# Kernel optimization log

Measured on AMD Instinct MI355X. Metric: run time of the kernel, lower is better.

Reference implementation:

```python
"""One inference step of a hybrid diffusion / flow-matching backbone (interleaved short-conv / chunked-gMLP / MLA trunk, context as an un-noised prefix).

Inputs:
  x_prompt  (BATCH, SEQ, D_MODEL)          context tokens of new requests (group i)
  x_sample  (DEC_BATCH, DEC_SEQ, D_MODEL)  noisy latent tokens, flattened GRID_W-wide grid (group ii)
  cache_ckv (DEC_BATCH, N_MLA_LAYERS, PAST_LEN, KV_RANK)  cached normalised compressed context KV latents
  cache_kpe (DEC_BATCH, N_MLA_LAYERS, PAST_LEN, QK_ROPE)  cached decoupled context keys (un-rotated: context has no position)
  c         (DEC_BATCH, D_MODEL)  conditioning vectors of the latent requests
  c_ctx     (D_MODEL,)            learned constant conditioning vector of context tokens
  followed by the weights.
Output tuple (y_prompt, y_sample, new_ckv, new_kpe):
  y_prompt (BATCH, SEQ, D_MODEL)
  y_sample (DEC_BATCH, DEC_SEQ, D_MODEL)
  new_ckv  (BATCH, N_MLA_LAYERS, SEQ, KV_RANK)
  new_kpe  (BATCH, N_MLA_LAYERS, SEQ, QK_ROPE)
Layer i uses token mixer i % 3 (0: short gated conv, 1: chunked gMLP, 2: multi-head latent attention), followed by a squared-ReLU MLP.
"""
import jax, jax.numpy as jnp
from jax import lax

D_MODEL = 2048
BATCH = 32
SEQ = 256
DEPTH = 4
DEC_BATCH = 4
DEC_SEQ = 2048
PAST_LEN = 512

GRID_W = 64
N_MIXERS = 3
N_CONV_LAYERS = (DEPTH + 2) // 3
N_GMLP_LAYERS = (DEPTH + 1) // 3
N_MLA_LAYERS = DEPTH // 3
CONV_WIDTH = 3
CHUNK = 128
GMLP_WIDTH = D_MODEL
GMLP_GROUPS = 16
GMLP_GROUP_DIM = GMLP_WIDTH // GMLP_GROUPS
N_HEADS = 16
QK_NOPE = 128
QK_ROPE = 64
V_DIM = 128
Q_RANK = 512
KV_RANK = 512
ROPE_THETA = 10000.0
D_FF = 4 * D_MODEL
N_MOD = 6
EPS = 1e-6
Q_BLOCK = 128


def rms_norm(x, g):
    x32 = x.astype(jnp.float32)
    y = x32 * lax.rsqrt(jnp.mean(x32 * x32, axis=-1, keepdims=True) + EPS)
    return (y * g.astype(jnp.float32)).astype(x.dtype)


def modulate(h, shift, scale):
    return h * (1 + scale) + shift


def short_conv_mixer(h, w_in, w_conv, w_out):
    L = h.shape[1]
    bg, cg, hv = jnp.split(h @ w_in, 3, axis=-1)
    pad = CONV_WIDTH // 2
    zp = jnp.pad(cg * hv, ((0, 0), (pad, CONV_WIDTH - 1 - pad), (0, 0)))
    conv = sum(zp[:, k:k + L] * w_conv[k] for k in range(CONV_WIDTH))
    return (bg * conv) @ w_out


def chunk_gmlp_mixer(h, w_in, g_v, w_s, b_s, w_out):
    Bn, L, _ = h.shape
    u, v = jnp.split(h @ w_in, 2, axis=-1)
    v = rms_norm(v, g_v).reshape(Bn, L // CHUNK, CHUNK, GMLP_GROUPS, GMLP_GROUP_DIM)
    v = jnp.einsum('gpq,bnqgd->bnpgd', w_s, v) + b_s.T[:, :, None]
    return (u * v.reshape(Bn, L, GMLP_WIDTH)) @ w_out


def rope_tables(L):
    n_rows = L // GRID_W
    rows = jnp.broadcast_to(jnp.arange(n_rows)[:, None], (n_rows, GRID_W)).reshape(-1)
    cols = jnp.broadcast_to(jnp.arange(GRID_W)[None, :], (n_rows, GRID_W)).reshape(-1)
    nf = QK_ROPE // 4
    inv = 1.0 / (ROPE_THETA ** (jnp.arange(nf, dtype=jnp.float32) / nf))
    ang_r = rows.astype(jnp.float32)[:, None] * inv
    ang_c = cols.astype(jnp.float32)[:, None] * inv
    return (jnp.cos(ang_r), jnp.sin(ang_r), jnp.cos(ang_c), jnp.sin(ang_c))


def rotate(x, cos, sin):
    x1, x2 = jnp.split(x, 2, axis=-1)
    return jnp.concatenate([x1 * cos - x2 * sin, x1 * sin + x2 * cos], axis=-1)


def apply_rope_2d(x, tables):
    cr, sr, cc, sc = [t.reshape((t.shape[0],) + (1,) * (x.ndim - 3) + (t.shape[1],)).astype(x.dtype) for t in tables]
    xr, xc = jnp.split(x, 2, axis=-1)
    return jnp.concatenate([rotate(xr, cr, sr), rotate(xc, cc, sc)], axis=-1)


def mla_project(h, w_q_a, g_q, w_q_b, w_kv_a, g_kv):
    Bn, L, _ = h.shape
    q = (rms_norm(h @ w_q_a, g_q) @ w_q_b).reshape(Bn, L, N_HEADS, QK_NOPE + QK_ROPE)
    kv = h @ w_kv_a
    ckv = rms_norm(kv[..., :KV_RANK], g_kv)
    kpe = kv[..., KV_RANK:]
    return q[..., :QK_NOPE], q[..., QK_NOPE:], ckv, kpe


def mla_attend(q_nope, q_pe, ckv, kpe, w_kv_b, w_o):
    Bn, Lq = q_nope.shape[:2]
    Lk = ckv.shape[1]
    kv = (ckv @ w_kv_b).reshape(Bn, Lk, N_HEADS, QK_NOPE + V_DIM)
    k_nope, v = kv[..., :QK_NOPE], kv[..., QK_NOPE:]
    nb = Lq // Q_BLOCK
    scale = (QK_NOPE + QK_ROPE) ** -0.5

    def to_blocks(t):
        return jnp.moveaxis(t.reshape((Bn, nb, Q_BLOCK) + t.shape[2:]), 1, 0)

    def block(args):
        qn, qp = args
        s = jnp.einsum('bqhd,bkhd->bhqk', qn, k_nope) + jnp.einsum('bqhr,bkr->bhqk', qp, kpe)
        p = jax.nn.softmax(s.astype(jnp.float32) * scale, axis=-1).astype(v.dtype)
        return jnp.einsum('bhqk,bkhd->bqhd', p, v)

    o = lax.map(block, (to_blocks(q_nope), to_blocks(q_pe)))
    o = jnp.moveaxis(o, 0, 1).reshape(Bn, Lq, N_HEADS * V_DIM)
    return o @ w_o


def sq_relu_mlp(h, w1, w2):
    return jnp.square(jax.nn.relu(h @ w1)) @ w2


def setup_inputs(seed: int = 0) -> dict:
    key = jax.random.key(seed)
    ks = iter(jax.random.split(key, 32))

    def nrm(shape, scale=1.0):
        return jax.random.normal(next(ks), shape, jnp.float32) * scale

    D = D_MODEL
    return {
        'x_prompt': nrm((BATCH, SEQ, D)),
        'x_sample': nrm((DEC_BATCH, DEC_SEQ, D)),
        'cache_ckv': nrm((DEC_BATCH, N_MLA_LAYERS, PAST_LEN, KV_RANK)),
        'cache_kpe': nrm((DEC_BATCH, N_MLA_LAYERS, PAST_LEN, QK_ROPE)),
        'c': nrm((DEC_BATCH, D)),
        'c_ctx': nrm((D,)),
        'ada_w': nrm((DEPTH, D, N_MOD * D), 0.5 * D ** -0.5),
        'ada_b': nrm((DEPTH, N_MOD * D), 0.02),
        'norm1': 1.0 + nrm((DEPTH, D), 0.02),
        'norm2': 1.0 + nrm((DEPTH, D), 0.02),
        'conv_w_in': nrm((N_CONV_LAYERS, D, 3 * D), D ** -0.5),
        'conv_w': nrm((N_CONV_LAYERS, CONV_WIDTH, D), 0.5),
        'conv_w_out': nrm((N_CONV_LAYERS, D, D), D ** -0.5),
        'gmlp_w_in': nrm((N_GMLP_LAYERS, D, 2 * GMLP_WIDTH), D ** -0.5),
        'gmlp_g_v': 1.0 + nrm((N_GMLP_LAYERS, GMLP_WIDTH), 0.02),
        'gmlp_w_s': nrm((N_GMLP_LAYERS, GMLP_GROUPS, CHUNK, CHUNK), CHUNK ** -0.5),
        'gmlp_b_s': 1.0 + nrm((N_GMLP_LAYERS, GMLP_GROUPS, CHUNK), 0.1),
        'gmlp_w_out': nrm((N_GMLP_LAYERS, GMLP_WIDTH, D), GMLP_WIDTH ** -0.5),
        'mla_w_q_a': nrm((N_MLA_LAYERS, D, Q_RANK), D ** -0.5),
        'mla_g_q': 1.0 + nrm((N_MLA_LAYERS, Q_RANK), 0.02),
        'mla_w_q_b': nrm((N_MLA_LAYERS, Q_RANK, N_HEADS * (QK_NOPE + QK_ROPE)), Q_RANK ** -0.5),
        'mla_w_kv_a': nrm((N_MLA_LAYERS, D, KV_RANK + QK_ROPE), D ** -0.5),
        'mla_g_kv': 1.0 + nrm((N_MLA_LAYERS, KV_RANK), 0.02),
        'mla_w_kv_b': nrm((N_MLA_LAYERS, KV_RANK, N_HEADS * (QK_NOPE + V_DIM)), KV_RANK ** -0.5),
        'mla_w_o': nrm((N_MLA_LAYERS, N_HEADS * V_DIM, D), (N_HEADS * V_DIM) ** -0.5),
        'mlp_w1': nrm((DEPTH, D, D_FF), D ** -0.5),
        'mlp_w2': nrm((DEPTH, D_FF, D), 0.7 * D_FF ** -0.5),
        'final_norm': 1.0 + nrm((D,), 0.02),
    }


def reference(x_prompt, x_sample, cache_ckv, cache_kpe, c, c_ctx, ada_w, ada_b, norm1, norm2,
              conv_w_in, conv_w, conv_w_out, gmlp_w_in, gmlp_g_v, gmlp_w_s, gmlp_b_s, gmlp_w_out,
              mla_w_q_a, mla_g_q, mla_w_q_b, mla_w_kv_a, mla_g_kv, mla_w_kv_b, mla_w_o,
              mlp_w1, mlp_w2, final_norm):
    rope = rope_tables(x_sample.shape[1])
    xp, xs = x_prompt, x_sample
    new_ckv, new_kpe = [], []
    for i in range(DEPTH):
        mod_p = (jax.nn.silu(c_ctx) @ ada_w[i] + ada_b[i])[None, None, :]
        mod_s = (jax.nn.silu(c) @ ada_w[i] + ada_b[i])[:, None, :]
        sh1p, sc1p, g1p, sh2p, sc2p, g2p = jnp.split(mod_p, N_MOD, axis=-1)
        sh1s, sc1s, g1s, sh2s, sc2s, g2s = jnp.split(mod_s, N_MOD, axis=-1)
        hp = modulate(rms_norm(xp, norm1[i]), sh1p, sc1p)
        hs = modulate(rms_norm(xs, norm1[i]), sh1s, sc1s)
        kind, j = i % N_MIXERS, i // N_MIXERS
        if kind == 0:
            yp = short_conv_mixer(hp, conv_w_in[j], conv_w[j], conv_w_out[j])
            ys = short_conv_mixer(hs, conv_w_in[j], conv_w[j], conv_w_out[j])
        elif kind == 1:
            yp = chunk_gmlp_mixer(hp, gmlp_w_in[j], gmlp_g_v[j], gmlp_w_s[j], gmlp_b_s[j], gmlp_w_out[j])
            ys = chunk_gmlp_mixer(hs, gmlp_w_in[j], gmlp_g_v[j], gmlp_w_s[j], gmlp_b_s[j], gmlp_w_out[j])
        else:
            qn_p, qp_p, ckv_p, kpe_p = mla_project(hp, mla_w_q_a[j], mla_g_q[j], mla_w_q_b[j], mla_w_kv_a[j], mla_g_kv[j])
            yp = mla_attend(qn_p, qp_p, ckv_p, kpe_p, mla_w_kv_b[j], mla_w_o[j])
            new_ckv.append(ckv_p)
            new_kpe.append(kpe_p)
            qn_s, qp_s, ckv_s, kpe_s = mla_project(hs, mla_w_q_a[j], mla_g_q[j], mla_w_q_b[j], mla_w_kv_a[j], mla_g_kv[j])
            qp_s = apply_rope_2d(qp_s, rope)
            kpe_s = apply_rope_2d(kpe_s, rope)
            ckv_all = jnp.concatenate([cache_ckv[:, j], ckv_s], axis=1)
            kpe_all = jnp.concatenate([cache_kpe[:, j], kpe_s], axis=1)
            ys = mla_attend(qn_s, qp_s, ckv_all, kpe_all, mla_w_kv_b[j], mla_w_o[j])
        xp = xp + g1p * yp
        xs = xs + g1s * ys
        hp = modulate(rms_norm(xp, norm2[i]), sh2p, sc2p)
        hs = modulate(rms_norm(xs, norm2[i]), sh2s, sc2s)
        xp = xp + g2p * sq_relu_mlp(hp, mlp_w1[i], mlp_w2[i])
        xs = xs + g2s * sq_relu_mlp(hs, mlp_w1[i], mlp_w2[i])
    y_prompt = rms_norm(xp, final_norm)
    y_sample = rms_norm(xs, final_norm)
    return (y_prompt, y_sample, jnp.stack(new_ckv, axis=1), jnp.stack(new_kpe, axis=1))
```

## Files before the change

### kernel.hip

```cpp
#include <hip/hip_runtime.h>
#include <cstdio>
#include <cstdint>
namespace pg8 {
#define PG8_LAS __attribute__((address_space(3)))
typedef unsigned short bf16_t;
typedef short bf16x8 __attribute__((ext_vector_type(8)));
typedef float f32x4 __attribute__((ext_vector_type(4)));
typedef unsigned u32x4 __attribute__((ext_vector_type(4)));
constexpr int BM = 256, BK = 64, HALF = 128, HTB = HALF * BK * 2  , STAGE_BYTES = 8 * HTB, NXCD = 8, WGM = 8;

__host__ __device__ __forceinline__ int lds_byte(int r, int c) { const int st = (r >> 4) * 2 + (c >> 5), rr = r & 15, cc = c & 31, ob = rr * 64 + cc * 2; return st * 1024 + (ob ^ (((ob >> 9) & 1) << 5)); }
__host__ __device__ __forceinline__ void stage_rc(int b, int& R, int& C) { const int st = b / 1024, sb = b % 1024, swz = sb ^ (((sb >> 9) & 1) << 5); R = (st >> 1) * 16 + swz / 64; C = (st & 1) * 32 + (swz % 64) / 2; }
__host__ __device__ __forceinline__ int perm32(int rho) { const int n = rho >> 4, i = rho & 15; return 8 * (i >> 2) + 4 * n + (i & 3); }

struct Unit { int pm, pn; };
struct Gemm { const bf16_t* A; const bf16_t* Bt; int M, N, K, krep; };

struct StaticOrder {
    int nM, nN, nwg, G, c;
    __host__ __device__ void init(int M, int N, int G_, int c_) { nM = M / BM; nN = N / BM; nwg = nM * nN; G = G_; c = c_; }
    __host__ __device__ bool next(int i, Unit& u) const {
        const long L = (long)i * G + c; if (L >= nwg) return false;
        int wgid = (int)L; { const int q = nwg / NXCD, r = nwg % NXCD, xcd = wgid % NXCD, off = wgid / NXCD; wgid = (xcd < r ? xcd * (q + 1) : r * (q + 1) + (xcd - r) * q) + off; }
        const int nig = WGM * nN, gid = wgid / nig, fm = gid * WGM, gsz = (nM - fm) < WGM ? (nM - fm) : WGM;
        u.pm = fm + ((wgid % nig) % gsz); u.pn = (wgid % nig) / gsz; return true;
    }
    __device__ __forceinline__ void a_ready(const Unit&) const {}
    __device__ __forceinline__ void done(const Unit&) const {}
};
__device__ __forceinline__ unsigned cvt_pk_bf16(float lo, float hi) { unsigned r; asm volatile("v_cvt_pk_bf16_f32 %0, %1, %2" : "=v"(r) : "v"(lo), "v"(hi)); return r; }
__device__ __forceinline__ int cond_of_tile(int pm) { return pm < 32 ? 0 : 1 + ((pm - 32) >> 3); }

struct EpiBf16 {
    static constexpr bool PERM = true, AFTER_DRAIN = false;
    bf16_t* O; int ldc; int act; float scale;
    __device__ __forceinline__ void operator()(const f32x4 (&acc)[2][2][4][2], const Unit& u, int wr, int wc, int fr, int fq) const {
        const int row0 = u.pm * BM + wr * 64 + fr, col0 = u.pn * BM + wc * 32 + 8 * fq;
        const f32x4 z4 = (f32x4){0.f, 0.f, 0.f, 0.f};
#pragma unroll
        for (int ai = 0; ai < 2; ++ai)
#pragma unroll
            for (int m = 0; m < 4; ++m) { bf16_t* rowp = O + (size_t)(row0 + ai * HALF + m * 16) * ldc + col0;
#pragma unroll
                for (int bj = 0; bj < 2; ++bj) { f32x4 v0 = acc[ai][bj][m][0] * scale, v1 = acc[ai][bj][m][1] * scale;
                    if (act) { v0 = __builtin_elementwise_max(v0, z4); v1 = __builtin_elementwise_max(v1, z4); v0 = v0 * v0; v1 = v1 * v1; }
                    u32x4 w; w.x = cvt_pk_bf16(v0[0], v0[1]); w.y = cvt_pk_bf16(v0[2], v0[3]); w.z = cvt_pk_bf16(v1[0], v1[1]); w.w = cvt_pk_bf16(v1[2], v1[3]);
                    *(u32x4*)(rowp + bj * HALF) = w; } }
    }
};
struct EpiRes {
    static constexpr bool PERM = true, AFTER_DRAIN = false;
    bf16_t* X; const float* gate; int ldx; int gstride; float scale;
    __device__ __forceinline__ void operator()(const f32x4 (&acc)[2][2][4][2], const Unit& u, int wr, int wc, int fr, int fq) const {
        const float* g = gate + (size_t)cond_of_tile(u.pm) * gstride;
        const int row0 = u.pm * BM + wr * 64 + fr, col0 = u.pn * BM + wc * 32 + 8 * fq;
        f32x4 gv[2][2];
#pragma unroll
        for (int bj = 0; bj < 2; ++bj)
#pragma unroll
            for (int n = 0; n < 2; ++n) gv[bj][n] = *(const f32x4*)(g + col0 + bj * HALF + 4 * n) * scale;
#pragma unroll
        for (int ai = 0; ai < 2; ++ai) {
            u32x4 old[4][2];
#pragma unroll
            for (int m = 0; m < 4; ++m)
#pragma unroll
                for (int bj = 0; bj < 2; ++bj) old[m][bj] = *(const u32x4*)(X + (size_t)(row0 + ai * HALF + m * 16) * ldx + col0 + bj * HALF);
#pragma unroll
            for (int m = 0; m < 4; ++m) { bf16_t* rowp = X + (size_t)(row0 + ai * HALF + m * 16) * ldx + col0;
#pragma unroll
                for (int bj = 0; bj < 2; ++bj) { const u32x4 o = old[m][bj]; const f32x4 a0 = acc[ai][bj][m][0], a1 = acc[ai][bj][m][1]; const f32x4 g0 = gv[bj][0], g1 = gv[bj][1];
                    u32x4 w;
                    w.x = cvt_pk_bf16(__uint_as_float(o.x << 16) + g0[0] * a0[0], __uint_as_float(o.x & 0xffff0000u) + g0[1] * a0[1]);
                    w.y = cvt_pk_bf16(__uint_as_float(o.y << 16) + g0[2] * a0[2], __uint_as_float(o.y & 0xffff0000u) + g0[3] * a0[3]);
                    w.z = cvt_pk_bf16(__uint_as_float(o.z << 16) + g1[0] * a1[0], __uint_as_float(o.z & 0xffff0000u) + g1[1] * a1[1]);
                    w.w = cvt_pk_bf16(__uint_as_float(o.w << 16) + g1[2] * a1[2], __uint_as_float(o.w & 0xffff0000u) + g1[3] * a1[3]);
                    *(u32x4*)(rowp + bj * HALF) = w; } }
            asm volatile("" ::: "memory"); }
    }
};

template <class Epi, class Sched, bool ALIGN_EPI = false, bool SP2 = false>
__device__ __forceinline__ void gemm_phase(PG8_LAS unsigned char* lds, const Gemm g, const Sched& S, const Epi& E) {
    int tid_l = threadIdx.x; asm volatile("" : "+v"(tid_l));
    const int tid = tid_l, wid = __builtin_amdgcn_readfirstlane(tid >> 6), lane = tid & 63, wr = wid >> 2, wc = wid & 3, fr = lane & 15, fq = lane >> 4;
    const int K = g.K, nt = K / BK, ntt = nt * g.krep;
    unsigned voffA[2], voffB[2];
#pragma unroll
    for (int i = 0; i < 2; ++i) { int R, C; stage_rc(tid * 16 + i * 8192, R, C); const int Rb = Epi::PERM ? ((R & ~31) + perm32(R & 31)) : R;
        voffA[i] = (unsigned)(R * K + C) * 2u; voffB[i] = (unsigned)(Rb * K + C) * 2u; }
    const size_t kstep = (size_t)(BK * 2);
    const size_t hstep = (size_t)HALF * K * 2;
    const size_t tstep = 2 * hstep;
    const unsigned ldsw = (unsigned)wid * 1024u;
    const int aoff = lds_byte(wr * 64 + fr, fq * 8), boff = lds_byte(wc * 32 + fr, fq * 8);
#define PG8_SA(b, h) (((b) * 2 + (h)) * HTB)
#define PG8_SB(b, h) ((4 + (b) * 2 + (h)) * HTB)
#define PG8_STAGE(bufoff, gbase, voff) do { _Pragma("unroll") for (int _i = 0; _i < 2; ++_i) \
        __builtin_amdgcn_global_load_lds((const unsigned*)((const char*)(gbase) + (voff)[_i]), (PG8_LAS unsigned*)(lds + (bufoff) + ldsw + _i * 8192), 16, 0, 0); } while (0)
#define PG8_LDA(dst, b, h) do { _Pragma("unroll") for (int m = 0; m < 4; ++m) _Pragma("unroll") for (int k = 0; k < 2; ++k) dst[m][k] = *(const PG8_LAS bf16x8*)(lds + PG8_SA(b, h) + aoff + m * 2048 + k * 1024); } while (0)
#define PG8_LDB(dst, b, h) do { _Pragma("unroll") for (int n = 0; n < 2; ++n) _Pragma("unroll") for (int k = 0; k < 2; ++k) dst[n][k] = *(const PG8_LAS bf16x8*)(lds + PG8_SB(b, h) + boff + n * 2048 + k * 1024); } while (0)
#define PG8_MMA(ai, bj, At, Bt) do { __builtin_amdgcn_s_setprio(1); _Pragma("unroll") for (int m = 0; m < 4; ++m) _Pragma("unroll") for (int n = 0; n < 2; ++n) _Pragma("unroll") for (int k = 0; k < 2; ++k) \
        acc[ai][bj][m][n] = __builtin_amdgcn_mfma_f32_16x16x32_bf16(Bt[n][k], At[m][k], acc[ai][bj][m][n], 0, 0, 0); __builtin_amdgcn_s_setprio(0); } while (0)
#define PG8_WAIT_V(n) asm volatile("s_waitcnt vmcnt(" #n ")" ::: "memory")
#define PG8_WAIT_L(n) asm volatile("s_waitcnt lgkmcnt(" #n ")" ::: "memory")
#define PG8_BAR __builtin_amdgcn_s_barrier()
#define PG8_SCHED __builtin_amdgcn_sched_barrier(0)
    Unit cur, nxt; int ui = 0;
    if (!S.next(0, cur)) return;
    f32x4 acc[2][2][4][2];
#pragma unroll
    for (int a = 0; a < 2; ++a)
#pragma unroll
        for (int b = 0; b < 2; ++b)
#pragma unroll
            for (int m = 0; m < 4; ++m)
#pragma unroll
                for (int n = 0; n < 2; ++n) acc[a][b][m][n] = (f32x4){0.f, 0.f, 0.f, 0.f};
    bf16x8 At[4][2], B0[2][2], B1[2][2];
    const char* cA = (const char*)g.A + (size_t)cur.pm * tstep; const char* cB = (const char*)g.Bt + (size_t)cur.pn * tstep;
    S.a_ready(cur);
    if constexpr (SP2) {
        PG8_STAGE(PG8_SB(0, 0), cB, voffB); PG8_STAGE(PG8_SB(0, 1), cB + hstep, voffB); PG8_STAGE(PG8_SA(0, 0), cA, voffA); PG8_STAGE(PG8_SA(0, 1), cA + hstep, voffA);
        if (wr == 1) PG8_BAR;
        PG8_WAIT_V(2); PG8_BAR;
        PG8_STAGE(PG8_SB(1, 0), cB + kstep, voffB); PG8_STAGE(PG8_SA(1, 0), cA + kstep, voffA); PG8_STAGE(PG8_SB(1, 1), cB + hstep + kstep, voffB);
        PG8_WAIT_V(6); PG8_BAR;
    } else {
        PG8_STAGE(PG8_SB(0, 0), cB, voffB); PG8_STAGE(PG8_SA(0, 0), cA, voffA); PG8_STAGE(PG8_SB(0, 1), cB + hstep, voffB); PG8_STAGE(PG8_SA(0, 1), cA + hstep, voffA);
        if (wr == 1) PG8_BAR;
        PG8_WAIT_V(4); PG8_BAR;
        PG8_STAGE(PG8_SB(1, 0), cB + kstep, voffB); PG8_STAGE(PG8_SA(1, 0), cA + kstep, voffA); PG8_STAGE(PG8_SB(1, 1), cB + hstep + kstep, voffB);
        PG8_WAIT_V(6); PG8_BAR;
    }
    for (;;) {
        const bool has_next = S.next(ui + 1, nxt);
        const char* nA = has_next ? (const char*)g.A + (size_t)nxt.pm * tstep : cA; const char* nB = has_next ? (const char*)g.Bt + (size_t)nxt.pn * tstep : cB;
        for (int t = 0, tm = 0; t < ntt; t += 2, tm = (tm + 2 == nt ? 0 : tm + 2)) {
            const bool last = (t == ntt - 2); const int tm2 = (tm + 2 == nt) ? 0 : tm + 2;
            const char* a1 = cA + (size_t)(tm + 1) * kstep;
            const char* a2 = last ? nA : cA + (size_t)tm2 * kstep; const char* b2 = last ? nB : cB + (size_t)tm2 * kstep;
            const char* a3 = a2 + kstep; const char* b3 = b2 + kstep;
            if (last && has_next) S.a_ready(nxt);
            if constexpr (SP2) {
            PG8_LDB(B0, 0, 0); PG8_LDB(B1, 0, 1); PG8_SCHED; PG8_LDA(At, 0, 0); PG8_STAGE(PG8_SA(1, 1), a1 + hstep, voffA);
            PG8_WAIT_V(8); PG8_WAIT_L(0); PG8_BAR; PG8_MMA(0, 0, At, B0); PG8_MMA(0, 1, At, B1); PG8_BAR; PG8_SCHED;
            PG8_LDA(At, 0, 1); PG8_STAGE(PG8_SB(0, 0), b2, voffB); PG8_STAGE(PG8_SB(0, 1), b2 + hstep, voffB); PG8_STAGE(PG8_SA(0, 0), a2, voffA);
            PG8_WAIT_V(8); PG8_WAIT_L(0); PG8_BAR; PG8_MMA(1, 0, At, B0); PG8_MMA(1, 1, At, B1); PG8_BAR; PG8_SCHED;
            PG8_LDB(B0, 1, 0); PG8_LDB(B1, 1, 1); PG8_SCHED; PG8_LDA(At, 1, 0); PG8_STAGE(PG8_SA(0, 1), a2 + hstep, voffA);
            PG8_WAIT_V(8); PG8_WAIT_L(0); PG8_BAR; PG8_MMA(0, 0, At, B0); PG8_MMA(0, 1, At, B1); PG8_BAR; PG8_SCHED;
            PG8_LDA(At, 1, 1); PG8_STAGE(PG8_SB(1, 0), b3, voffB); PG8_STAGE(PG8_SB(1, 1), b3 + hstep, voffB); PG8_STAGE(PG8_SA(1, 0), a3, voffA);
            PG8_WAIT_V(8); PG8_WAIT_L(0); PG8_BAR; PG8_MMA(1, 0, At, B0); PG8_MMA(1, 1, At, B1); PG8_BAR; PG8_SCHED;
            } else {
            PG8_LDB(B0, 0, 0); PG8_SCHED; PG8_LDA(At, 0, 0); PG8_STAGE(PG8_SA(1, 1), a1 + hstep, voffA);
            PG8_WAIT_L(8); PG8_BAR; PG8_WAIT_L(0); PG8_MMA(0, 0, At, B0); PG8_BAR; PG8_SCHED;
            PG8_LDB(B1, 0, 1); PG8_STAGE(PG8_SB(0, 0), b2, voffB);
            PG8_BAR; PG8_WAIT_L(0); PG8_MMA(0, 1, At, B1); PG8_BAR;
            PG8_LDA(At, 0, 1); PG8_STAGE(PG8_SA(0, 0), a2, voffA);
            PG8_BAR; PG8_WAIT_L(0); PG8_MMA(1, 0, At, B0); PG8_BAR; PG8_SCHED;
            PG8_STAGE(PG8_SB(0, 1), b2 + hstep, voffB);
            PG8_WAIT_V(6); PG8_BAR; PG8_MMA(1, 1, At, B1); PG8_BAR;
            PG8_LDB(B0, 1, 0); PG8_SCHED; PG8_LDA(At, 1, 0); PG8_STAGE(PG8_SA(0, 1), a2 + hstep, voffA);
            PG8_WAIT_L(8); PG8_BAR; PG8_WAIT_L(0); PG8_MMA(0, 0, At, B0); PG8_BAR; PG8_SCHED;
            PG8_LDB(B1, 1, 1); PG8_STAGE(PG8_SB(1, 0), b3, voffB);
            PG8_BAR; PG8_WAIT_L(0); PG8_MMA(0, 1, At, B1); PG8_BAR;
            PG8_LDA(At, 1, 1); PG8_STAGE(PG8_SA(1, 0), a3, voffA);
            PG8_BAR; PG8_WAIT_L(0); PG8_MMA(1, 0, At, B0); PG8_BAR; PG8_SCHED;
            PG8_STAGE(PG8_SB(1, 1), b3 + hstep, voffB);
            PG8_WAIT_V(6); PG8_BAR; PG8_MMA(1, 1, At, B1); PG8_BAR;
            }
        }
        if constexpr (ALIGN_EPI) { if (wr == 0) PG8_BAR; }
        if constexpr (!Epi::AFTER_DRAIN) { E(acc, cur, wr, wc, fr, fq); S.done(cur); }
        if (!has_next) break;
#pragma unroll
        for (int a = 0; a < 2; ++a)
#pragma unroll
            for (int b = 0; b < 2; ++b)
#pragma unroll
                for (int m = 0; m < 4; ++m)
#pragma unroll
                    for (int n = 0; n < 2; ++n) acc[a][b][m][n] = (f32x4){0.f, 0.f, 0.f, 0.f};
        cur = nxt; cA = nA; cB = nB; ++ui;
        if constexpr (ALIGN_EPI) { if (wr == 1) PG8_BAR; }
    }
    PG8_WAIT_V(0);
    if constexpr (!ALIGN_EPI) { if (wr == 0) PG8_BAR; }
    PG8_BAR;
    if constexpr (Epi::AFTER_DRAIN) { E.fused(acc, cur, wr, wc, fr, fq, lds, wid, lane); S.done(cur); }
#undef PG8_SA
#undef PG8_SB
#undef PG8_STAGE
#undef PG8_LDA
#undef PG8_LDB
#undef PG8_MMA
#undef PG8_WAIT_V
#undef PG8_WAIT_L
#undef PG8_BAR
#undef PG8_SCHED
}
}
namespace att {
#define ATT_LAS __attribute__((address_space(3)))
typedef unsigned short bf16_t;
using bf16x8 = __attribute__((ext_vector_type(8))) short;
using s16x4  = __attribute__((ext_vector_type(4))) short;
using f32x16 = __attribute__((ext_vector_type(16))) float;
using f32x4  = __attribute__((ext_vector_type(4))) float;
using u32x4  = __attribute__((ext_vector_type(4))) unsigned;
constexpr int NW = 8, QBLK = 32, KVBLK = 64;
constexpr int LDQ = 3072, LDKV = 4096, LDO = 2048, LDKPE = 64;
constexpr float SCALE = 0.07216878364870322f;
constexpr float THR = 8.f;
constexpr int SHM_V = KVBLK * 128 * 2, SHM_K = KVBLK * 192 * 2;
constexpr int OFF_V = 0, OFF_K = 2 * SHM_V, OFF_WS = OFF_K + 2 * SHM_K, LDS_BYTES = OFF_WS + NW * 64 * 4;
#define ATT_KSWZ(row, colB) ((row) * 384 + ((colB) ^ (((row) & 7) << 4)))
#define ATT_SBAR() __builtin_amdgcn_sched_barrier(0)
__device__ __forceinline__ int crow(int r, int hi) { return (r & 3) + 8 * (r >> 2) + 4 * hi; }
__device__ __forceinline__ unsigned cvtpk(float lo, float hi) { unsigned r; asm volatile("v_cvt_pk_bf16_f32 %0, %1, %2" : "=v"(r) : "v"(lo), "v"(hi)); return r; }
__device__ __forceinline__ float bf2f(short s) { return __uint_as_float(((unsigned)(unsigned short)s) << 16); }

__device__ __forceinline__ void partialSM(f32x16& p0, f32x16& p1, float& m_reg, float& mn, float& alpha) {
  constexpr float C = SCALE * 1.4426950408889634f;
  float pmax = p0[0];
#pragma unroll
  for (int r = 1; r < 16; ++r) pmax = fmaxf(pmax, p0[r]);
#pragma unroll
  for (int r = 0; r < 16; ++r) pmax = fmaxf(pmax, p1[r]);
  { auto rr = __builtin_amdgcn_permlane32_swap(__float_as_uint(pmax), __float_as_uint(pmax), false, false);
    pmax = fmaxf(__uint_as_float(rr[0]), __uint_as_float(rr[1])); }
  if (__builtin_expect(__all(pmax - m_reg <= THR / SCALE), 1)) { mn = m_reg; alpha = 1.f; }
  else { mn = fmaxf(m_reg, pmax); alpha = __builtin_amdgcn_exp2f((m_reg - mn) * C); m_reg = mn; }
  float mnC = -mn * C;
#pragma unroll
  for (int r = 0; r < 16; ++r) p0[r] = fmaf(p0[r], C, mnC);
#pragma unroll
  for (int r = 0; r < 16; ++r) p1[r] = fmaf(p1[r], C, mnC);
#pragma unroll
  for (int r = 0; r < 16; ++r) p0[r] = __builtin_amdgcn_exp2f(p0[r]);
}
__device__ __forceinline__ void finishSM(f32x16& p0, f32x16& p1, float alpha, float& l_reg, bf16x8& pa0, bf16x8& pa1, bf16x8& pa2, bf16x8& pa3) {
#pragma unroll
  for (int r = 0; r < 16; ++r) p1[r] = __builtin_amdgcn_exp2f(p1[r]);
  float ps = 0;
#pragma unroll
  for (int r = 0; r < 16; ++r) ps += p0[r];
#pragma unroll
  for (int r = 0; r < 16; ++r) ps += p1[r];
  { auto rr = __builtin_amdgcn_permlane32_swap(__float_as_uint(ps), __float_as_uint(ps), false, false);
    ps = __uint_as_float(rr[0]) + __uint_as_float(rr[1]); }
  l_reg = l_reg * alpha + ps;
#define ATT_PK4(P, BASE, OUT) do { unsigned a0 = cvtpk(P[BASE + 0], P[BASE + 1]), a1 = cvtpk(P[BASE + 2], P[BASE + 3]);   \
    unsigned b0 = cvtpk(P[BASE + 4], P[BASE + 5]), b1 = cvtpk(P[BASE + 6], P[BASE + 7]);                              \
    auto r0 = __builtin_amdgcn_permlane32_swap(a0, b0, false, false); auto r1 = __builtin_amdgcn_permlane32_swap(a1, b1, false, false); \
    u32x4 w = {r0[0], r1[0], r0[1], r1[1]}; OUT = __builtin_bit_cast(bf16x8, w); } while (0)
  ATT_PK4(p0, 0, pa0); ATT_PK4(p0, 8, pa1); ATT_PK4(p1, 0, pa2); ATT_PK4(p1, 8, pa3);
#undef ATT_PK4
}
__device__ __forceinline__ void qkt(f32x16& p0, f32x16& p1, const ATT_LAS char* Ks, const bf16x8 (&qr)[12], int r32, int hi) {
  p0 = f32x16{}; p1 = f32x16{};
#pragma unroll
  for (int d0 = 0; d0 < 12; ++d0) { const int cb = (d0 * 16 + hi * 8) * 2;
    const bf16x8 b0 = *reinterpret_cast<const ATT_LAS bf16x8*>(Ks + ATT_KSWZ(r32, cb));
    const bf16x8 b1 = *reinterpret_cast<const ATT_LAS bf16x8*>(Ks + ATT_KSWZ(32 + r32, cb));
    p0 = __builtin_amdgcn_mfma_f32_32x32x16_bf16(b0, qr[d0], p0, 0, 0, 0);
    p1 = __builtin_amdgcn_mfma_f32_32x32x16_bf16(b1, qr[d0], p1, 0, 0, 0); }
}
__device__ __forceinline__ int v_st(int k, int c) { const int kk = (k & ~0xC) | ((k & 4) << 1) | ((k & 8) >> 1); return ((kk >> 3) * 4 + (c >> 5)) * 512 + ((kk & 7) * 32 + (c & 31)) * 2; }
__device__ __forceinline__ int v_rd_base(int lane) { return ((lane & 3) << 3) | (((lane >> 2) & 3) << 6) | (((lane >> 4) & 1) << 5) | (((lane >> 5) & 1) << 8); }
constexpr int v_rd_off(int d0, int ks, int half) { return d0 * 512 + ks * 4096 + half * 2048; }
template <int OFF> __device__ __forceinline__ s16x4 tr_read(int vb) {
  s16x4 r; asm volatile("ds_read_b64_tr_b16 %0, %1 offset:%2" : "=&v"(r) : "v"(vb), "i"(OFF) : "memory"); return r;
}
template <int D0> __device__ __forceinline__ void pv_one(f32x16& od, int vb, bf16x8 pa0, bf16x8 pa1, bf16x8 pa2, bf16x8 pa3) {
  const s16x4 l0 = tr_read<v_rd_off(D0, 0, 0)>(vb), h0 = tr_read<v_rd_off(D0, 0, 1)>(vb), l1 = tr_read<v_rd_off(D0, 1, 0)>(vb), h1 = tr_read<v_rd_off(D0, 1, 1)>(vb);
  const s16x4 l2 = tr_read<v_rd_off(D0, 2, 0)>(vb), h2 = tr_read<v_rd_off(D0, 2, 1)>(vb), l3 = tr_read<v_rd_off(D0, 3, 0)>(vb), h3 = tr_read<v_rd_off(D0, 3, 1)>(vb);
  asm volatile("s_waitcnt lgkmcnt(0)" ::: "memory"); ATT_SBAR();
#define ATT_PK(L, H) (bf16x8){L[0], L[1], L[2], L[3], H[0], H[1], H[2], H[3]}
  od = __builtin_amdgcn_mfma_f32_32x32x16_bf16(pa0, ATT_PK(l0, h0), od, 0, 0, 0);
  od = __builtin_amdgcn_mfma_f32_32x32x16_bf16(pa1, ATT_PK(l1, h1), od, 0, 0, 0);
  od = __builtin_amdgcn_mfma_f32_32x32x16_bf16(pa2, ATT_PK(l2, h2), od, 0, 0, 0);
  od = __builtin_amdgcn_mfma_f32_32x32x16_bf16(pa3, ATT_PK(l3, h3), od, 0, 0, 0);
#undef ATT_PK
}

__device__ __forceinline__ void attn_unit(ATT_LAS unsigned char* lds, const bf16_t* __restrict__ Q, const bf16_t* __restrict__ KV, const bf16_t* __restrict__ KPE,
                                          bf16_t* __restrict__ O, int nkeys, int rope, int t0, const float* __restrict__ ROPE) {
  int tid_l = threadIdx.x; asm volatile("" : "+v"(tid_l));
  const int tid = tid_l, wid = tid >> 6, lane = tid & 63, r32 = lane & 31, hi = lane >> 5;
  ATT_LAS char* V_lds = (ATT_LAS char*)lds + OFF_V; ATT_LAS char* K_lds = (ATT_LAS char*)lds + OFF_K;
  ATT_LAS float* wsf = (ATT_LAS float*)((ATT_LAS char*)lds + OFF_WS) + wid * 64; ATT_LAS float* li_l = wsf; ATT_LAS float* al_l = wsf + 32;
  float m_reg = -1e30f, l_reg = 0.f; f32x16 o[4] = {}; bf16x8 qr[12];
  const bf16_t* Qw = Q + (size_t)(wid * QBLK + r32) * LDQ + hi * 8;
#pragma unroll
  for (int d0 = 0; d0 < 12; ++d0) qr[d0] = *reinterpret_cast<const bf16x8*>(Qw + d0 * 16);
  if (rope) {
    const int t = t0 + wid * QBLK + r32;
#pragma unroll
    for (int hf = 0; hf < 2; ++hf) {
      const int pos = hf ? (t & 63) : (t >> 6);
      const f32x4* tp = reinterpret_cast<const f32x4*>(ROPE + (size_t)(pos * 16 + hi * 8) * 2);
      const bf16x8 a = qr[8 + 2 * hf], b = qr[9 + 2 * hf]; u32x4 na, nb;
#pragma unroll
      for (int q = 0; q < 4; ++q) { const f32x4 cs = tp[q];
        const float x1a = bf2f(a[2 * q]), x2a = bf2f(b[2 * q]), x1b = bf2f(a[2 * q + 1]), x2b = bf2f(b[2 * q + 1]);
        na[q] = cvtpk(x1a * cs[0] - x2a * cs[1], x1b * cs[2] - x2b * cs[3]);
        nb[q] = cvtpk(x1a * cs[1] + x2a * cs[0], x1b * cs[3] + x2b * cs[2]); }
      qr[8 + 2 * hf] = __builtin_bit_cast(bf16x8, na); qr[9 + 2 * hf] = __builtin_bit_cast(bf16x8, nb);
    }
  }
  const int sr = tid >> 4, sc = (tid & 15) * 8, vst0 = v_st(sr, sc), vst1 = v_st(32 + sr, sc), kr = tid >> 3, kc = (tid & 7) * 8;
  const int vb0 = (int)(unsigned)(size_t)V_lds + v_rd_base(lane);
  bf16x8 vs0, vs1, ks0, ks1, kp0;
#define ATT_SLOAD(k0) do { const bf16_t* kvp = KV + (size_t)((k0) + sr) * LDKV + sc; \
    ks0 = *reinterpret_cast<const bf16x8*>(kvp); ks1 = *reinterpret_cast<const bf16x8*>(kvp + (size_t)32 * LDKV); \
    vs0 = *reinterpret_cast<const bf16x8*>(kvp + 128); vs1 = *reinterpret_cast<const bf16x8*>(kvp + (size_t)32 * LDKV + 128); \
    kp0 = *reinterpret_cast<const bf16x8*>(KPE + (size_t)((k0) + kr) * LDKPE + kc); } while (0)
#define ATT_SWRITE(b) do { *reinterpret_cast<ATT_LAS bf16x8*>(V_lds + (b) * SHM_V + vst0) = vs0; *reinterpret_cast<ATT_LAS bf16x8*>(V_lds + (b) * SHM_V + vst1) = vs1; \
    *reinterpret_cast<ATT_LAS bf16x8*>(K_lds + (b) * SHM_K + ATT_KSWZ(sr, sc * 2)) = ks0; *reinterpret_cast<ATT_LAS bf16x8*>(K_lds + (b) * SHM_K + ATT_KSWZ(32 + sr, sc * 2)) = ks1; \
    *reinterpret_cast<ATT_LAS bf16x8*>(K_lds + (b) * SHM_K + ATT_KSWZ(kr, 256 + kc * 2)) = kp0; } while (0)
  const int NT = nkeys / KVBLK;
  ATT_SLOAD(0); ATT_SWRITE(0); __syncthreads();
  for (int j = 0; j < NT; ++j) {
    const int b = j & 1;
    if (j + 1 < NT) ATT_SLOAD((j + 1) * KVBLK);
    f32x16 p0, p1; float mn, alpha; bf16x8 pa0, pa1, pa2, pa3;
    qkt(p0, p1, K_lds + b * SHM_K, qr, r32, hi);
    partialSM(p0, p1, m_reg, mn, alpha);
    if (__any(alpha < 1.f)) {
      if (hi == 0) al_l[r32] = alpha;
      asm volatile("s_waitcnt lgkmcnt(0)" ::: "memory");
#pragma unroll
      for (int r = 0; r < 16; ++r) { const float av = al_l[crow(r, hi)];
#pragma unroll
        for (int d = 0; d < 4; ++d) o[d][r] *= av; }
    }
    finishSM(p0, p1, alpha, l_reg, pa0, pa1, pa2, pa3); ATT_SBAR();
    const int vb = vb0 + b * SHM_V;
    pv_one<0>(o[0], vb, pa0, pa1, pa2, pa3); pv_one<1>(o[1], vb, pa0, pa1, pa2, pa3); pv_one<2>(o[2], vb, pa0, pa1, pa2, pa3); pv_one<3>(o[3], vb, pa0, pa1, pa2, pa3);
    if (j + 1 < NT) ATT_SWRITE(b ^ 1);
    __syncthreads();
  }
  if (hi == 0) li_l[r32] = l_reg;
  asm volatile("s_waitcnt lgkmcnt(0)" ::: "memory");
  bf16_t* Ow = O + (size_t)(wid * QBLK) * LDO;
#pragma unroll
  for (int r = 0; r < 16; ++r) { const int orow = crow(r, hi); const float rl = __builtin_amdgcn_rcpf(li_l[orow]);
#pragma unroll
    for (int d0 = 0; d0 < 4; ++d0) { const float v = o[d0][r] * rl; unsigned u = __float_as_uint(v); u += 0x7fffu + ((u >> 16) & 1u);
      Ow[(size_t)orow * LDO + d0 * 32 + r32] = (bf16_t)(u >> 16); } }
  asm volatile("s_waitcnt lgkmcnt(0)" ::: "memory");
#undef ATT_SLOAD
#undef ATT_SWRITE
}
}

constexpr int NWAVES = 8;
constexpr int DM = 2048, NTOK = 16384, NPROMPT = 8192, DFF = 8192, NLAYER = 4;
constexpr int SEQ_S = 2048, PAST = 512, LKS = PAST + SEQ_S, NKVROWS = NPROMPT + 4 * LKS;
constexpr int MODROW = 6 * DM;
constexpr int KS_MOD = 16;
constexpr float EPS = 1e-6f;
#ifndef MK_MULTI
#define MK_MULTI 0
#endif

constexpr size_t MiB = 1u << 20;
constexpr size_t WS_CTL = 0, CTL_ZERO_BYTES = 32768;
constexpr size_t WS_MODF = 1 * MiB;
constexpr size_t WS_ROPE = WS_MODF + (size_t)NLAYER * 5 * MODROW * 4;
constexpr size_t WS_MODP = 2 * MiB;
constexpr size_t WS_WS = 17 * MiB;
constexpr size_t WS_MLA_A = 18 * MiB;
constexpr size_t WS_QB = 23 * MiB, WS_KVB = 26 * MiB, WS_WO = 30 * MiB;
constexpr size_t WS_GIN = 38 * MiB, WS_GOUT = 54 * MiB;
constexpr size_t WS_COUT = 62 * MiB, WS_CIN = 78 * MiB;
constexpr size_t WS_W1 = 126 * MiB, WS_W2 = 254 * MiB;
constexpr size_t WS_X = 382 * MiB;
constexpr size_t WS_H = 510 * MiB;
constexpr size_t WS_A2 = 574 * MiB;
constexpr size_t WS_BIG = 638 * MiB;
constexpr size_t WS_ABF = WS_BIG, WS_Q = WS_BIG + 40 * MiB, WS_QAN = WS_BIG + 136 * MiB, WS_CKV = WS_BIG + 152 * MiB, WS_KPE = WS_BIG + 170 * MiB;
constexpr size_t WS_KV = 894 * MiB;
constexpr size_t WS_END = 1038 * MiB;
static_assert(WS_ROPE + 64 * 16 * 2 * 4 <= WS_MODP && WS_MODP + (size_t)KS_MOD * NLAYER * 5 * MODROW * 4 <= WS_WS && WS_KPE + (size_t)NKVROWS * 64 * 2 <= WS_KV, "d_ws map");
constexpr int CW_BAR = 4096;
constexpr size_t OUT_Y = 0, OUT_CKV = (size_t)NTOK * DM, OUT_KPE = OUT_CKV + (size_t)NPROMPT * 512, OUT_END = OUT_KPE + (size_t)NPROMPT * 64;

constexpr int RING_OFF = 0, RING_BYTES = 131072;
constexpr int MISC_OFF = RING_BYTES;
constexpr int LDS_BYTES = 147456;
static_assert(att::LDS_BYTES <= RING_BYTES, "attention LDS");

#define GAS __attribute__((address_space(1)))
#define LAS __attribute__((address_space(3)))
typedef unsigned short bf16;
typedef unsigned v4u __attribute__((ext_vector_type(4)));
typedef unsigned v2u __attribute__((ext_vector_type(2)));
typedef float f32x4 __attribute__((ext_vector_type(4)));
typedef short bf16x8 __attribute__((ext_vector_type(8)));
#define LDS_WAIT() asm volatile("s_waitcnt lgkmcnt(0)" ::: "memory")
#define VM_WAIT() asm volatile("s_waitcnt vmcnt(0)" ::: "memory")
__device__ __forceinline__ unsigned f2bf(float f) { unsigned u = __builtin_bit_cast(unsigned, f); return (u + 0x7fffu + ((u >> 16) & 1u)) >> 16; }
__device__ __forceinline__ unsigned pk2(float lo, float hi) { return f2bf(lo) | (f2bf(hi) << 16); }
__device__ __forceinline__ float bf2f(short s) { return __uint_as_float(((unsigned)(unsigned short)s) << 16); }
__device__ __forceinline__ float wave_sum(float v) {
#pragma unroll
    for (int o = 1; o < 64; o <<= 1) v += __shfl_xor(v, o);
    return v;
}
__device__ __forceinline__ int cond_of_row(int row) { return row < NPROMPT ? 0 : 1 + ((row - NPROMPT) >> 11); }

#define XB_TMO      128
#define XB_XCNT(j)  (256  + 64 * (j))
#define XB_XSUB(j)  (1280 + 64 * (j))
#define XB_XGEN(j)  (2304 + 64 * (j))
#define XB_TOP      3328
#define XB_TOPGEN   3392
#define XCD_BAR_WORDS 3456
#define XB_SPIN_CAP (1u << 18)

__device__ __forceinline__ unsigned xb_ld(unsigned* p)              { return __hip_atomic_load(p, __ATOMIC_RELAXED, __HIP_MEMORY_SCOPE_AGENT); }
__device__ __forceinline__ unsigned xb_add(unsigned* p, unsigned v) { return __hip_atomic_fetch_add(p, v, __ATOMIC_RELAXED, __HIP_MEMORY_SCOPE_AGENT); }
__device__ __forceinline__ unsigned xb_xcc_id() { return (unsigned)__builtin_amdgcn_s_getreg((3 << 11) | 20) & 0xFu; }
#define XB_SPIN(cond, bar) do { unsigned _sp = 0; while (cond) { __builtin_amdgcn_s_sleep(1); \
    if ((++_sp & 255u) == 0u) { if (xb_ld(&(bar)[XB_TMO])) break; if (_sp > XB_SPIN_CAP) { atomicAdd(&(bar)[XB_TMO], 1u); break; } } } } while (0)

struct XcdBarrier {
    unsigned* bar; unsigned x;
    volatile LAS unsigned* st;
};

__device__ __forceinline__ XcdBarrier xcd_barrier_post(unsigned* bar, volatile LAS unsigned* st) {
    XcdBarrier b; b.bar = bar; b.x = xb_xcc_id(); b.st = st;
    if (threadIdx.x == 0) (void)xb_add(&bar[XB_XCNT(b.x)], 1u);
    return b;
}
__device__ __forceinline__ void xcd_barrier_complete(unsigned* bar, unsigned x, unsigned& nloc, unsigned& nx) {
    const unsigned G = gridDim.x * gridDim.y * gridDim.z;
    unsigned sum, cnt, mine, sp = 0u;
    for (;;) {
        sum = 0u; cnt = 0u; mine = 0u;
#pragma unroll
        for (unsigned j = 0; j < 16; ++j) { const unsigned c = xb_ld(&bar[XB_XCNT(j)]); sum += c; cnt += (c > 0u) ? 1u : 0u; mine = (j == x) ? c : mine; }
        if (sum == G) break;
        __builtin_amdgcn_s_sleep(1);
        if ((++sp & 255u) == 0u) { if (xb_ld(&bar[XB_TMO])) break; if (sp > XB_SPIN_CAP) { atomicAdd(&bar[XB_TMO], 1u); break; } }
    }
    nloc = mine > 0u ? mine : 1u; nx = cnt > 0u ? cnt : 1u;
}

__device__ __forceinline__ void xcd_barrier(const XcdBarrier& b) {
    asm volatile("s_waitcnt vmcnt(0)" ::: "memory");
    __syncthreads();
    if (threadIdx.x == 0) {
        unsigned* bar = b.bar;
        __builtin_amdgcn_s_waitcnt(0);
        unsigned nloc = b.st[0], nx = b.st[1];
        if (nloc == 0u) { xcd_barrier_complete(bar, b.x, nloc, nx); b.st[0] = nloc; b.st[1] = nx; }
        const unsigned old = xb_add(&bar[XB_XSUB(b.x)], 1u);
        const unsigned gen = old / nloc;
        if (old + 1u == (gen + 1u) * nloc) {
            __builtin_amdgcn_fence(__ATOMIC_RELEASE, "agent");
            asm volatile("s_waitcnt vmcnt(0)" ::: "memory");
            const unsigned og = xb_add(&bar[XB_TOP], 1u);
            const unsigned tg = og / nx;
            if (og + 1u == (tg + 1u) * nx) xb_add(&bar[XB_TOPGEN], 1u);
            else XB_SPIN(xb_ld(&bar[XB_TOPGEN]) == tg, bar);
            __builtin_amdgcn_fence(__ATOMIC_ACQUIRE, "agent");
            xb_add(&bar[XB_XGEN(b.x)], 1u);
            asm volatile("s_waitcnt vmcnt(0)" ::: "memory");
        } else {
            XB_SPIN(xb_ld(&bar[XB_XGEN(b.x)]) == gen, bar);
            __builtin_amdgcn_fence(__ATOMIC_ACQUIRE, "agent");
            asm volatile("s_waitcnt vmcnt(0)" ::: "memory");
        }
    }
    __syncthreads();
}
constexpr int N_MOD = NLAYER * (MODROW / 256) * KS_MOD;
constexpr int I_CIN = (DM / 64) * (6144 / 32), I_SQ = (DM / 64) * (DM / 32), I_GIN = (DM / 64) * (4096 / 32), I_QA = (DM / 64) * (512 / 32), I_KVA = (DM / 64) * (576 / 32),
              I_QB = (512 / 64) * (3072 / 32), I_KVB = (512 / 64) * (4096 / 32), I_W1 = (DM / 64) * (DFF / 32), I_W2 = (DFF / 64) * (DM / 32);
constexpr int N_TR = 2 * I_CIN + 2 * I_SQ + I_GIN + I_SQ + I_QA + I_KVA + I_QB + I_KVB + I_SQ + 4 * I_W1 + 4 * I_W2;
constexpr int N_WSI = 512, N_ZI = 768, N_P0 = N_MOD + N_TR + N_WSI + N_ZI;

struct Ptrs {
    const float *xp, *xs, *cache_ckv, *cache_kpe, *c, *c_ctx, *ada_w, *ada_b, *norm1, *norm2, *conv_w_in, *conv_w, *conv_w_out, *gmlp_w_in, *gmlp_g_v, *gmlp_w_s, *gmlp_b_s, *gmlp_w_out,
                *mla_w_q_a, *mla_g_q, *mla_w_q_b, *mla_w_kv_a, *mla_g_kv, *mla_w_kv_b, *mla_w_o, *mlp_w1, *mlp_w2, *final_norm;
    float* out; unsigned char* ws;
};

struct Args { const float* in[28]; float* out; unsigned char* ws; int ph_lo, ph_hi; };
__device__ __forceinline__ Ptrs make_ptrs() {
    const __attribute__((address_space(4))) Args* ap = (const __attribute__((address_space(4))) Args*)__builtin_amdgcn_kernarg_segment_ptr();
    asm volatile("" : "+s"(ap));
    Ptrs P;
    P.xp = ap->in[0]; P.xs = ap->in[1]; P.cache_ckv = ap->in[2]; P.cache_kpe = ap->in[3]; P.c = ap->in[4]; P.c_ctx = ap->in[5]; P.ada_w = ap->in[6]; P.ada_b = ap->in[7];
    P.norm1 = ap->in[8]; P.norm2 = ap->in[9]; P.conv_w_in = ap->in[10]; P.conv_w = ap->in[11]; P.conv_w_out = ap->in[12]; P.gmlp_w_in = ap->in[13]; P.gmlp_g_v = ap->in[14];
    P.gmlp_w_s = ap->in[15]; P.gmlp_b_s = ap->in[16]; P.gmlp_w_out = ap->in[17]; P.mla_w_q_a = ap->in[18]; P.mla_g_q = ap->in[19]; P.mla_w_q_b = ap->in[20]; P.mla_w_kv_a = ap->in[21];
    P.mla_g_kv = ap->in[22]; P.mla_w_kv_b = ap->in[23]; P.mla_w_o = ap->in[24]; P.mlp_w1 = ap->in[25]; P.mlp_w2 = ap->in[26]; P.final_norm = ap->in[27];
    P.out = ap->out; P.ws = ap->ws;
    return P;
}
struct Ctx { int tid, lane, wave, G, bx, gw, NGW; };
__device__ __forceinline__ Ctx make_ctx() {
    int t = threadIdx.x; asm volatile("" : "+v"(t));
    int b = blockIdx.x; asm volatile("" : "+s"(b));
    Ctx C; C.tid = t; C.lane = t & 63; C.wave = __builtin_amdgcn_readfirstlane(t >> 6); C.G = gridDim.x; C.bx = b;
    const int vcu = (C.G % 8 == 0) ? (b % 8) * (C.G / 8) + b / 8 : b;
    C.gw = vcu * NWAVES + C.wave; C.NGW = C.G * NWAVES;
    return C;
}

__device__ __forceinline__ void p0_transpose_item(const float* W, int K, int N, bf16* WT, int row_off, LAS float* scr, int item, int lane) {
    const int nblk = N / 32, kb = item / nblk, nb = item - kb * nblk, k0 = 64 * kb, n0 = 32 * nb;
    const int lk = lane >> 3, ln = (lane & 7) * 4;
    f32x4 v[8];
#pragma unroll
    for (int i = 0; i < 8; ++i) v[i] = *(const f32x4*)(W + (size_t)(k0 + 8 * i + lk) * N + n0 + ln);
#pragma unroll
    for (int i = 0; i < 8; ++i) { LAS float* d = scr + (8 * i + lk) * 33 + ln; d[0] = v[i][0]; d[1] = v[i][1]; d[2] = v[i][2]; d[3] = v[i][3]; }
    LDS_WAIT(); asm volatile("" ::: "memory");
    const int c = lane & 7;
#pragma unroll
    for (int j = 0; j < 4; ++j) { const int n = (lane >> 3) + 8 * j; const LAS float* s = scr + (8 * c) * 33 + n;
        v4u o; o.x = pk2(s[0 * 33], s[1 * 33]); o.y = pk2(s[2 * 33], s[3 * 33]); o.z = pk2(s[4 * 33], s[5 * 33]); o.w = pk2(s[6 * 33], s[7 * 33]);
        *(v4u*)(WT + (size_t)(row_off + n0 + n) * K + k0 + 8 * c) = o; }
    LDS_WAIT(); asm volatile("" ::: "memory");
}


__device__ __forceinline__ void p0a_phase(LAS unsigned char* lds) {
    const Ctx C = make_ctx(); const Ptrs P = make_ptrs(); const int gw = C.gw, NGW = C.NGW, tid = C.tid, wave = C.wave, lane = C.lane;
    LAS float* silu = (LAS float*)lds;
    for (int i = tid; i < 5 * DM; i += NWAVES * 64) { const int cd = i >> 11, k = i & (DM - 1); const float x = cd == 0 ? P.c_ctx[k] : P.c[(cd - 1) * DM + k]; silu[i] = x / (1.f + expf(-x)); }
    __syncthreads();
    LAS float* scr = (LAS float*)(lds + 40960 + wave * 8448);
    float* modp = (float*)(P.ws + WS_MODP);
    for (int it = gw; it < N_P0; it += NGW) {
        if (it < N_MOD) {
            const int L = it / (N_MOD / NLAYER), rem = it - L * (N_MOD / NLAYER), jb = rem / KS_MOD, ks = rem - jb * KS_MOD;
            const float* W = P.ada_w + ((size_t)L * DM + (size_t)ks * 128) * MODROW + jb * 256 + lane * 4;
            f32x4 acc[5];
#pragma unroll
            for (int cd = 0; cd < 5; ++cd) acc[cd] = (f32x4){0.f, 0.f, 0.f, 0.f};
            for (int k = 0; k < 128; k += 16) { f32x4 w[16];
#pragma unroll
                for (int i = 0; i < 16; ++i) w[i] = *(const f32x4*)(W + (size_t)(k + i) * MODROW);
#pragma unroll
                for (int i = 0; i < 16; ++i)
#pragma unroll
                    for (int cd = 0; cd < 5; ++cd) acc[cd] += w[i] * silu[cd * DM + ks * 128 + k + i]; }
#pragma unroll
            for (int cd = 0; cd < 5; ++cd) *(f32x4*)(modp + ((size_t)(ks * NLAYER + L) * 5 + cd) * MODROW + jb * 256 + lane * 4) = acc[cd];
            continue; }
        int r = it - N_MOD;
        if (r < N_TR) {
            const float* W; int K, N, ro = 0; size_t dst;
            if (r < 2 * I_CIN) { const int l = r / I_CIN; r -= l * I_CIN; W = P.conv_w_in + (size_t)l * DM * 6144; K = DM; N = 6144; dst = WS_CIN + (size_t)l * 6144 * DM * 2; }
            else if ((r -= 2 * I_CIN) < 2 * I_SQ) { const int l = r / I_SQ; r -= l * I_SQ; W = P.conv_w_out + (size_t)l * DM * DM; K = DM; N = DM; dst = WS_COUT + (size_t)l * DM * DM * 2; }
            else if ((r -= 2 * I_SQ) < I_GIN) { W = P.gmlp_w_in; K = DM; N = 4096; dst = WS_GIN; }
            else if ((r -= I_GIN) < I_SQ) { W = P.gmlp_w_out; K = DM; N = DM; dst = WS_GOUT; }
            else if ((r -= I_SQ) < I_QA) { W = P.mla_w_q_a; K = DM; N = 512; dst = WS_MLA_A; }
            else if ((r -= I_QA) < I_KVA) { W = P.mla_w_kv_a; K = DM; N = 576; dst = WS_MLA_A; ro = 512; }
            else if ((r -= I_KVA) < I_QB) { W = P.mla_w_q_b; K = 512; N = 3072; dst = WS_QB; }
            else if ((r -= I_QB) < I_KVB) { W = P.mla_w_kv_b; K = 512; N = 4096; dst = WS_KVB; }
            else if ((r -= I_KVB) < I_SQ) { W = P.mla_w_o; K = DM; N = DM; dst = WS_WO; }
            else if ((r -= I_SQ) < 4 * I_W1) { const int l = r / I_W1; r -= l * I_W1; W = P.mlp_w1 + (size_t)l * DM * DFF; K = DM; N = DFF; dst = WS_W1 + (size_t)l * DFF * DM * 2; }
            else { r -= 4 * I_W1; const int l = r / I_W2; r -= l * I_W2; W = P.mlp_w2 + (size_t)l * DFF * DM; K = DFF; N = DM; dst = WS_W2 + (size_t)l * DM * DFF * 2; }
            p0_transpose_item(W, K, N, (bf16*)(P.ws + dst), ro, scr, r, lane);
            continue; }
        r -= N_TR;
        if (r < N_WSI) { const float* s = P.gmlp_w_s + (size_t)r * 512 + lane * 8; const f32x4 a = *(const f32x4*)s, b = *(const f32x4*)(s + 4);
            v4u o; o.x = pk2(a[0], a[1]); o.y = pk2(a[2], a[3]); o.z = pk2(b[0], b[1]); o.w = pk2(b[2], b[3]); *(v4u*)((bf16*)(P.ws + WS_WS) + (size_t)r * 512 + lane * 8) = o; continue; }
        r -= N_WSI;
        { v4u z; z.x = 0u; z.y = 0u; z.z = 0u; z.w = 0u; *(v4u*)((bf16*)(P.ws + WS_MLA_A) + (size_t)1088 * DM + (size_t)r * 512 + lane * 8) = z; }
    }
    __syncthreads();
}

__device__ __forceinline__ void sincos_d(double a, double& sn, double& cs) {
    const double k = rint(a * 0.63661977236758134308); double r = fma(-k, 1.57079632679489655800, a); r = fma(-k, 6.12323399573676603587e-17, r);
    const double r2 = r * r;
    const double s = r * (1.0 + r2 * (-1.0 / 6 + r2 * (1.0 / 120 + r2 * (-1.0 / 5040 + r2 * (1.0 / 362880 + r2 * (-1.0 / 39916800 + r2 * (1.0 / 6227020800.0 + r2 * (-1.0 / 1307674368000.0))))))));
    const double c = 1.0 + r2 * (-0.5 + r2 * (1.0 / 24 + r2 * (-1.0 / 720 + r2 * (1.0 / 40320 + r2 * (-1.0 / 3628800 + r2 * (1.0 / 479001600 + r2 * (-1.0 / 87178291200.0 + r2 * (1.0 / 20922789888000.0))))))));
    const int q = ((int)k) & 3;
    sn = q == 0 ? s : q == 1 ? c : q == 2 ? -s : -c;
    cs = q == 0 ? c : q == 1 ? -s : q == 2 ? -c : s;
}
__device__ __forceinline__ void p0b_phase() {
    const Ctx C = make_ctx(); const Ptrs P = make_ptrs(); const int gtid = C.bx * (NWAVES * 64) + C.tid, NT = C.G * NWAVES * 64;
    const float* modp = (const float*)(P.ws + WS_MODP); float* modf = (float*)(P.ws + WS_MODF);
    for (int i = gtid; i < NLAYER * 5 * MODROW; i += NT) {
        const int cidx = i & (DM - 1), lcs = i >> 11, slot = lcs % 6, lc = lcs / 6, L = lc / 5, cd = lc - 5 * L, j = slot * DM + cidx;
        float v = P.ada_b[L * MODROW + j];
#pragma unroll
        for (int ks = 0; ks < KS_MOD; ++ks) v += modp[((size_t)(ks * NLAYER + L) * 5 + cd) * MODROW + j];
        if (slot == 1) v = P.norm1[L * DM + cidx] * (1.f + v);
        if (slot == 4) v = P.norm2[L * DM + cidx] * (1.f + v);
        modf[i] = v; }
    float* rope = (float*)(P.ws + WS_ROPE);
    for (int i = gtid; i < 64 * 16; i += NT) { const int pos = i >> 4, j = i & 15;
        double inv = 1.0; for (int q = 0; q < j; ++q) inv *= 0.56234132519034908039;
        const float ang = (float)pos * (float)inv; double sn, cs; sincos_d((double)ang, sn, cs);
        rope[2 * i] = (float)cs; rope[2 * i + 1] = (float)sn; }
}

__device__ __forceinline__ void norm_phase(int L, int which, bool first) {
    const Ctx C = make_ctx(); const Ptrs P = make_ptrs(); const int gw = C.gw, NGW = C.NGW, lane = C.lane;
    const float* modf = (const float*)(P.ws + WS_MODF); bf16* X = (bf16*)(P.ws + WS_X); bf16* H = (bf16*)(P.ws + WS_H);
    for (int r0 = gw * 8; r0 < NTOK; r0 += NGW * 8) {
        const int cd = cond_of_row(r0);
        const float* wp = modf + ((size_t)(L * 5 + cd) * 6 + (which ? 4 : 1)) * DM + lane * 8;
        const float* sp = modf + ((size_t)(L * 5 + cd) * 6 + (which ? 3 : 0)) * DM + lane * 8;
        f32x4 wv[4][2], sv[4][2];
#pragma unroll
        for (int j = 0; j < 4; ++j) { wv[j][0] = *(const f32x4*)(wp + 512 * j); wv[j][1] = *(const f32x4*)(wp + 512 * j + 4); sv[j][0] = *(const f32x4*)(sp + 512 * j); sv[j][1] = *(const f32x4*)(sp + 512 * j + 4); }
        for (int rr = 0; rr < 8; ++rr) { const int row = r0 + rr;
            f32x4 v[4][2]; float ss = 0.f;
            if (first) { const float* src = (row < NPROMPT ? P.xp + (size_t)row * DM : P.xs + (size_t)(row - NPROMPT) * DM) + lane * 8;
#pragma unroll
                for (int j = 0; j < 4; ++j) { v[j][0] = *(const f32x4*)(src + 512 * j); v[j][1] = *(const f32x4*)(src + 512 * j + 4); }
#pragma unroll
                for (int j = 0; j < 4; ++j) { v4u o; o.x = pk2(v[j][0][0], v[j][0][1]); o.y = pk2(v[j][0][2], v[j][0][3]); o.z = pk2(v[j][1][0], v[j][1][1]); o.w = pk2(v[j][1][2], v[j][1][3]);
                    *(v4u*)(X + (size_t)row * DM + lane * 8 + 512 * j) = o;
                    v[j][0] = (f32x4){__uint_as_float(o.x << 16), __uint_as_float(o.x & 0xffff0000u), __uint_as_float(o.y << 16), __uint_as_float(o.y & 0xffff0000u)};
                    v[j][1] = (f32x4){__uint_as_float(o.z << 16), __uint_as_float(o.z & 0xffff0000u), __uint_as_float(o.w << 16), __uint_as_float(o.w & 0xffff0000u)}; }
            } else { const bf16* src = X + (size_t)row * DM + lane * 8;
                v4u o[4];
#pragma unroll
                for (int j = 0; j < 4; ++j) o[j] = *(const v4u*)(src + 512 * j);
#pragma unroll
                for (int j = 0; j < 4; ++j) {
                    v[j][0] = (f32x4){__uint_as_float(o[j].x << 16), __uint_as_float(o[j].x & 0xffff0000u), __uint_as_float(o[j].y << 16), __uint_as_float(o[j].y & 0xffff0000u)};
                    v[j][1] = (f32x4){__uint_as_float(o[j].z << 16), __uint_as_float(o[j].z & 0xffff0000u), __uint_as_float(o[j].w << 16), __uint_as_float(o[j].w & 0xffff0000u)}; } }
#pragma unroll
            for (int j = 0; j < 4; ++j)
#pragma unroll
                for (int h = 0; h < 2; ++h) ss += (v[j][h][0] * v[j][h][0] + v[j][h][1] * v[j][h][1]) + (v[j][h][2] * v[j][h][2] + v[j][h][3] * v[j][h][3]);
            const float rstd = 1.0f / sqrtf(wave_sum(ss) * (1.f / DM) + EPS);
#pragma unroll
            for (int j = 0; j < 4; ++j) { const f32x4 h0 = v[j][0] * rstd * wv[j][0] + sv[j][0], h1 = v[j][1] * rstd * wv[j][1] + sv[j][1];
                v4u o; o.x = pk2(h0[0], h0[1]); o.y = pk2(h0[2], h0[3]); o.z = pk2(h1[0], h1[1]); o.w = pk2(h1[2], h1[3]);
                *(v4u*)(H + (size_t)row * DM + lane * 8 + 512 * j) = o; }
        }
    }
}
__device__ __forceinline__ void final_norm_phase() {
    const Ctx C = make_ctx(); const Ptrs P = make_ptrs(); const int gw = C.gw, NGW = C.NGW, lane = C.lane;
    const bf16* X = (const bf16*)(P.ws + WS_X);
    f32x4 wv[4][2];
#pragma unroll
    for (int j = 0; j < 4; ++j) { wv[j][0] = *(const f32x4*)(P.final_norm + lane * 8 + 512 * j); wv[j][1] = *(const f32x4*)(P.final_norm + lane * 8 + 512 * j + 4); }
    for (int row = gw; row < NTOK; row += NGW) {
        const bf16* src = X + (size_t)row * DM + lane * 8;
        v4u o[4]; f32x4 v[4][2]; float ss = 0.f;
#pragma unroll
        for (int j = 0; j < 4; ++j) o[j] = *(const v4u*)(src + 512 * j);
#pragma unroll
        for (int j = 0; j < 4; ++j) {
            v[j][0] = (f32x4){__uint_as_float(o[j].x << 16), __uint_as_float(o[j].x & 0xffff0000u), __uint_as_float(o[j].y << 16), __uint_as_float(o[j].y & 0xffff0000u)};
            v[j][1] = (f32x4){__uint_as_float(o[j].z << 16), __uint_as_float(o[j].z & 0xffff0000u), __uint_as_float(o[j].w << 16), __uint_as_float(o[j].w & 0xffff0000u)};
#pragma unroll
            for (int h = 0; h < 2; ++h) ss += (v[j][h][0] * v[j][h][0] + v[j][h][1] * v[j][h][1]) + (v[j][h][2] * v[j][h][2] + v[j][h][3] * v[j][h][3]); }
        const float rstd = 1.0f / sqrtf(wave_sum(ss) * (1.f / DM) + EPS);
        float* yo = P.out + OUT_Y + (size_t)row * DM + lane * 8;
#pragma unroll
        for (int j = 0; j < 4; ++j) { *(f32x4*)(yo + 512 * j) = v[j][0] * rstd * wv[j][0]; *(f32x4*)(yo + 512 * j + 4) = v[j][1] * rstd * wv[j][1]; }
    }
}

__device__ __forceinline__ void conv_elem_phase(int jl) {
    const Ctx C = make_ctx(); const Ptrs P = make_ptrs(); const int gw = C.gw, NGW = C.NGW, lane = C.lane;
    const bf16* U = (const bf16*)(P.ws + WS_BIG); bf16* A2 = (bf16*)(P.ws + WS_A2); const float* cw = P.conv_w + (size_t)jl * 3 * DM;
    for (int item = gw; item < (NTOK / 16) * 4; item += NGW) {
        const int s = item >> 2, cb = item & 3, r0 = s * 16, c = cb * 512 + lane * 8;
        const int seqlen = r0 < NPROMPT ? 256 : SEQ_S, t0 = r0 & (seqlen - 1);
        float w0[8], w1[8], w2[8], zp[8], zc[8], zn[8];
#pragma unroll
        for (int e = 0; e < 8; ++e) { w0[e] = cw[c + e]; w1[e] = cw[DM + c + e]; w2[e] = cw[2 * DM + c + e]; }
#define CONV_Z(dst, row) do { const bf16* up = U + (size_t)(row) * 6144 + c; const bf16x8 cg = *(const bf16x8*)(up + DM), hv = *(const bf16x8*)(up + 2 * DM); \
        _Pragma("unroll") for (int e = 0; e < 8; ++e) dst[e] = bf2f(cg[e]) * bf2f(hv[e]); } while (0)
        if (t0 == 0) {
#pragma unroll
            for (int e = 0; e < 8; ++e) zp[e] = 0.f; }
        else CONV_Z(zp, r0 - 1);
        CONV_Z(zc, r0);
#pragma unroll 4
        for (int rr = 0; rr < 16; ++rr) { const int r = r0 + rr;
            if (t0 + rr == seqlen - 1) {
#pragma unroll
                for (int e = 0; e < 8; ++e) zn[e] = 0.f; }
            else CONV_Z(zn, r + 1);
            const bf16x8 bg = *(const bf16x8*)(U + (size_t)r * 6144 + c);
            float a[8];
#pragma unroll
            for (int e = 0; e < 8; ++e) { a[e] = bf2f(bg[e]) * (w0[e] * zp[e] + w1[e] * zc[e] + w2[e] * zn[e]); zp[e] = zc[e]; zc[e] = zn[e]; }
            v4u o; o.x = pk2(a[0], a[1]); o.y = pk2(a[2], a[3]); o.z = pk2(a[4], a[5]); o.w = pk2(a[6], a[7]);
            *(v4u*)(A2 + (size_t)r * DM + c) = o; }
#undef CONV_Z
    }
}

__device__ __forceinline__ void gmlp_spatial_phase(LAS unsigned char* lds) {
    const Ctx C = make_ctx(); const Ptrs P = make_ptrs(); const int G = C.G, c = C.bx;
    const int tid = C.tid, wid = tid >> 6, lane = tid & 63, r32 = lane & 31, hi = lane >> 5;
    const bf16* UV = (const bf16*)(P.ws + WS_BIG); bf16* A2 = (bf16*)(P.ws + WS_A2); const bf16* WSb = (const bf16*)(P.ws + WS_WS);
    LAS float* rs = (LAS float*)(lds + 65536);
    for (int u = c; u < 256; u += G) {
        const int n = u >> 1, hh = u & 1, R0 = n * 128;
        for (int qq = 0; qq < 16; ++qq) { const int q = wid * 16 + qq; const bf16* vr = UV + (size_t)(R0 + q) * 4096 + DM + lane * 8; float ss = 0.f;
#pragma unroll
            for (int j = 0; j < 4; ++j) { const bf16x8 x = *(const bf16x8*)(vr + 512 * j);
#pragma unroll
                for (int e = 0; e < 8; ++e) { const float f = bf2f(x[e]); ss += f * f; } }
            ss = wave_sum(ss); if (lane == 0) rs[q] = 1.0f / sqrtf(ss * (1.f / DM) + EPS); }
        __syncthreads();
        const int sr = tid >> 4, sc = (tid & 15) * 8, mi = wid & 3, dh = wid >> 2;
        for (int gi = 0; gi < 8; ++gi) { const int g = hh * 8 + gi, c0 = g * 128; LAS unsigned char* Vb = lds + (gi & 1) * 32768;
            const f32x4 ga = *(const f32x4*)(P.gmlp_g_v + c0 + sc), gb = *(const f32x4*)(P.gmlp_g_v + c0 + sc + 4);
#pragma unroll
            for (int i = 0; i < 4; ++i) { const int q = sr + 32 * i; const bf16x8 x = *(const bf16x8*)(UV + (size_t)(R0 + q) * 4096 + DM + c0 + sc); const float r = rs[q];
                v4u o; o.x = pk2(bf2f(x[0]) * r * ga[0], bf2f(x[1]) * r * ga[1]); o.y = pk2(bf2f(x[2]) * r * ga[2], bf2f(x[3]) * r * ga[3]);
                o.z = pk2(bf2f(x[4]) * r * gb[0], bf2f(x[5]) * r * gb[1]); o.w = pk2(bf2f(x[6]) * r * gb[2], bf2f(x[7]) * r * gb[3]);
                *(LAS v4u*)(Vb + (q >> 6) * 16384 + att::v_st(q & 63, sc)) = o; }
            __syncthreads();
            bf16x8 pa[2][4];
#pragma unroll
            for (int t = 0; t < 2; ++t)
#pragma unroll
                for (int s = 0; s < 4; ++s) pa[t][s] = *(const bf16x8*)(WSb + ((size_t)g * 128 + 32 * mi + r32) * 128 + 64 * t + 16 * s + 8 * hi);
            att::f32x16 od0 = {}, od1 = {};
#pragma unroll
            for (int t = 0; t < 2; ++t) { const int vb = (int)(unsigned)(size_t)Vb + t * 16384 + dh * 1024 + att::v_rd_base(lane);
                att::pv_one<0>(od0, vb, pa[t][0], pa[t][1], pa[t][2], pa[t][3]); att::pv_one<1>(od1, vb, pa[t][0], pa[t][1], pa[t][2], pa[t][3]); }
#pragma unroll
            for (int r = 0; r < 16; ++r) { const int p = 32 * mi + att::crow(r, hi); const float bias = P.gmlp_b_s[g * 128 + p]; const size_t row = (size_t)(R0 + p);
#pragma unroll
                for (int e = 0; e < 2; ++e) { const int col = c0 + 32 * (2 * dh + e) + r32; const float val = (e ? od1[r] : od0[r]) + bias;
                    const float uval = bf2f((short)UV[row * 4096 + col]); A2[row * DM + col] = (bf16)f2bf(uval * val); } }
        }
        __syncthreads();
    }
}

__device__ __forceinline__ void mla_thin_phase() {
    const Ctx C = make_ctx(); const Ptrs P = make_ptrs(); const int gw = C.gw, NGW = C.NGW, lane = C.lane;
    const bf16* ABF = (const bf16*)(P.ws + WS_ABF); bf16* QAN = (bf16*)(P.ws + WS_QAN); bf16* CKV = (bf16*)(P.ws + WS_CKV); bf16* KPE = (bf16*)(P.ws + WS_KPE); const float* rope = (const float*)(P.ws + WS_ROPE);
    const f32x4 gq0 = *(const f32x4*)(P.mla_g_q + lane * 8), gq1 = *(const f32x4*)(P.mla_g_q + lane * 8 + 4), gk0 = *(const f32x4*)(P.mla_g_kv + lane * 8), gk1 = *(const f32x4*)(P.mla_g_kv + lane * 8 + 4);
    for (int item = gw; item < NKVROWS; item += NGW) {
        if (item < NTOK) { const int row = item; const bf16* base = ABF + (size_t)row * 1280;
            const int dst = row < NPROMPT ? row : NPROMPT + ((row - NPROMPT) >> 11) * LKS + PAST + ((row - NPROMPT) & (SEQ_S - 1));
            { const bf16x8 x = *(const bf16x8*)(base + lane * 8); float f[8], ss = 0.f;
#pragma unroll
              for (int e = 0; e < 8; ++e) { f[e] = bf2f(x[e]); ss += f[e] * f[e]; }
              const float r = 1.0f / sqrtf(wave_sum(ss) * (1.f / 512) + EPS);
              v4u o; o.x = pk2(f[0] * r * gq0[0], f[1] * r * gq0[1]); o.y = pk2(f[2] * r * gq0[2], f[3] * r * gq0[3]); o.z = pk2(f[4] * r * gq1[0], f[5] * r * gq1[1]); o.w = pk2(f[6] * r * gq1[2], f[7] * r * gq1[3]);
              *(v4u*)(QAN + (size_t)row * 512 + lane * 8) = o; }
            { const bf16x8 x = *(const bf16x8*)(base + 512 + lane * 8); float f[8], ss = 0.f;
#pragma unroll
              for (int e = 0; e < 8; ++e) { f[e] = bf2f(x[e]); ss += f[e] * f[e]; }
              const float r = 1.0f / sqrtf(wave_sum(ss) * (1.f / 512) + EPS);
              f32x4 y0, y1;
#pragma unroll
              for (int e = 0; e < 4; ++e) { y0[e] = f[e] * r * gk0[e]; y1[e] = f[4 + e] * r * gk1[e]; }
              v4u o; o.x = pk2(y0[0], y0[1]); o.y = pk2(y0[2], y0[3]); o.z = pk2(y1[0], y1[1]); o.w = pk2(y1[2], y1[3]);
              *(v4u*)(CKV + (size_t)dst * 512 + lane * 8) = o;
              if (row < NPROMPT) { float* oc = P.out + OUT_CKV + (size_t)row * 512 + lane * 8; *(f32x4*)oc = y0; *(f32x4*)(oc + 4) = y1; } }
            { const float x = bf2f((short)base[1024 + lane]);
              if (row < NPROMPT) { P.out[OUT_KPE + (size_t)row * 64 + lane] = x; KPE[(size_t)dst * 64 + lane] = (bf16)f2bf(x); }
              else { const int t = (row - NPROMPT) & (SEQ_S - 1), w = lane & 31, j = w & 15, pos = (lane >> 5) ? (t & 63) : (t >> 6);
                  const float cs = rope[2 * (pos * 16 + j)], sn = rope[2 * (pos * 16 + j) + 1]; const float xo = __shfl_xor(x, 16);
                  const float y = (w >> 4) ? (xo * sn + x * cs) : (x * cs - xo * sn);
                  KPE[(size_t)dst * 64 + lane] = (bf16)f2bf(y); } }
        } else { const int cr = item - NTOK, b = cr >> 9, p = cr & (PAST - 1), dst = NPROMPT + b * LKS + p;
            const float* s = P.cache_ckv + (size_t)cr * 512 + lane * 8; const f32x4 a = *(const f32x4*)s, bb = *(const f32x4*)(s + 4);
            v4u o; o.x = pk2(a[0], a[1]); o.y = pk2(a[2], a[3]); o.z = pk2(bb[0], bb[1]); o.w = pk2(bb[2], bb[3]);
            *(v4u*)(CKV + (size_t)dst * 512 + lane * 8) = o;
            KPE[(size_t)dst * 64 + lane] = (bf16)f2bf(P.cache_kpe[(size_t)cr * 64 + lane]); }
    }
}

__device__ __forceinline__ void attn_phase(LAS unsigned char* lds) {
    const Ctx C = make_ctx(); const Ptrs P = make_ptrs(); const int G = C.G, c = C.bx;
    const bf16* Q = (const bf16*)(P.ws + WS_Q); const bf16* KV = (const bf16*)(P.ws + WS_KV); const bf16* KPE = (const bf16*)(P.ws + WS_KPE); bf16* O = (bf16*)(P.ws + WS_A2); const float* rope = (const float*)(P.ws + WS_ROPE);
    for (int id = c; id < 1024; id += G) {
        int h, qrow0, kvrow0, nkeys, rp, t0;
        if (id < 512) { const int x = id & 7, y = id >> 3, qb = y & 7, bh = x + 8 * (y >> 3), b = bh >> 4; h = bh & 15;
            qrow0 = NPROMPT + b * SEQ_S + qb * 256; kvrow0 = NPROMPT + b * LKS; nkeys = LKS; rp = 1; t0 = qb * 256; }
        else { const int i2 = id - 512, b = i2 >> 4; h = i2 & 15; qrow0 = b * 256; kvrow0 = b * 256; nkeys = 256; rp = 0; t0 = 0; }
        att::attn_unit(lds, Q + (size_t)qrow0 * att::LDQ + h * 192, KV + (size_t)kvrow0 * att::LDKV + h * 256, KPE + (size_t)kvrow0 * 64,
                       O + (size_t)qrow0 * att::LDO + h * 128, nkeys, rp, t0, rope);
    }
}

#ifndef KREP_G1
#define KREP_G1 1
#endif
#ifndef KREP_G2
#define KREP_G2 1
#endif
#ifndef KREP_W1
#define KREP_W1 1
#endif
#ifndef KREP_W2
#define KREP_W2 1
#endif
#ifndef REP_P0
#define REP_P0 1
#endif
#ifndef REP_NORM
#define REP_NORM 1
#endif
#ifndef REP_G1
#define REP_G1 1
#endif
#ifndef REP_THIN
#define REP_THIN 1
#endif
#ifndef REP_QKV
#define REP_QKV 1
#endif
#ifndef REP_ATT
#define REP_ATT 1
#endif
#ifndef REP_G2
#define REP_G2 1
#endif
#ifndef REP_W1
#define REP_W1 1
#endif
#ifndef REP_W2
#define REP_W2 1
#endif
#ifndef EN_P0
#define EN_P0 1
#endif
#ifndef EN_NORM
#define EN_NORM 1
#endif
#ifndef EN_G1
#define EN_G1 1
#endif
#ifndef EN_THIN
#define EN_THIN 1
#endif
#ifndef EN_QKV
#define EN_QKV 1
#endif
#ifndef EN_ATT
#define EN_ATT 1
#endif
#ifndef EN_G2
#define EN_G2 1
#endif
#ifndef EN_W1
#define EN_W1 1
#endif
#ifndef EN_W2
#define EN_W2 1
#endif
constexpr int N_PHASE_IDS = 2 + 9 * NLAYER + 1;
__global__ void __launch_bounds__(NWAVES * 64, 2) mk_fwd(Args args) {
    extern __shared__ __attribute__((aligned(16))) unsigned char lds_raw[];
    LAS unsigned char* lds = (LAS unsigned char*)lds_raw;
    const int tid = threadIdx.x;
    unsigned char* ws0 = args.ws;
    if (tid < 4) ((LAS unsigned*)(lds + MISC_OFF))[tid] = 0u;
    __syncthreads();
    XcdBarrier bar = xcd_barrier_post((unsigned*)(ws0 + WS_CTL) + CW_BAR, (volatile LAS unsigned*)(lds + MISC_OFF));
    const int lo = args.ph_lo, hi = args.ph_hi; const bool fused = (hi - lo) > 1;
#define PH(id) (lo <= (id) && (id) < hi)
#define SEAM() do { if (fused) xcd_barrier(bar); } while (0)

    if (EN_P0 && PH(0)) {
_Pragma("unroll 1") for (int rep = 0; rep < REP_P0; ++rep) { p0a_phase(lds); SEAM(); } }
    if (EN_P0 && PH(1)) {
_Pragma("unroll 1") for (int rep = 0; rep < REP_P0; ++rep) { p0b_phase(); SEAM(); } }

    for (int L = 0; L < NLAYER; ++L) {
        const int kind = L % 3, jl = L / 3, pb = 2 + 9 * L;
        if (EN_NORM && PH(pb + 0)) {
_Pragma("unroll 1") for (int rep = 0; rep < REP_NORM; ++rep) { norm_phase(L, 0, L == 0); SEAM(); } }
        if (EN_G1 && PH(pb + 1)) {
_Pragma("unroll 1") for (int rep = 0; rep < REP_G1; ++rep) {
            const Ctx C = make_ctx(); const Ptrs P = make_ptrs(); unsigned char* ws = P.ws; const int G = C.G, bx = C.bx; const float* modf = (const float*)(ws + WS_MODF); (void)modf;
            const bf16* Bt = kind == 0 ? (const bf16*)(ws + WS_CIN) + (size_t)jl * 6144 * DM : kind == 1 ? (const bf16*)(ws + WS_GIN) : (const bf16*)(ws + WS_MLA_A);
            const int N = kind == 0 ? 6144 : kind == 1 ? 4096 : 1280;
            pg8::Gemm g{(const bf16*)(ws + WS_H), Bt, NTOK, N, DM, KREP_G1}; pg8::StaticOrder S; S.init(NTOK, N, G, bx);
            pg8::EpiBf16 E{(bf16*)(ws + WS_BIG), N, 0, 1.0f / KREP_G1};
            pg8::gemm_phase<pg8::EpiBf16, pg8::StaticOrder, true, true>(lds + RING_OFF, g, S, E);
            SEAM(); } }
        if (EN_THIN && PH(pb + 2)) {
_Pragma("unroll 1") for (int rep = 0; rep < REP_THIN; ++rep) {
            if (kind == 0) conv_elem_phase(jl);
            else if (kind == 1) gmlp_spatial_phase(lds + RING_OFF);
            else mla_thin_phase();
            SEAM(); } }
        if (kind == 2) {
            if (EN_QKV && PH(pb + 3)) {
_Pragma("unroll 1") for (int rep = 0; rep < REP_QKV; ++rep) {
                const Ctx C = make_ctx(); const Ptrs P = make_ptrs(); unsigned char* ws = P.ws; const int G = C.G, bx = C.bx; const float* modf = (const float*)(ws + WS_MODF); (void)modf;
                { pg8::Gemm g{(const bf16*)(ws + WS_QAN), (const bf16*)(ws + WS_QB), NTOK, 3072, 512, 1}; pg8::StaticOrder S; S.init(NTOK, 3072, G, bx);
                  pg8::EpiBf16 E{(bf16*)(ws + WS_Q), 3072, 0, 1.0f};
                  pg8::gemm_phase<pg8::EpiBf16, pg8::StaticOrder, true, true>(lds + RING_OFF, g, S, E); }
                { pg8::Gemm g{(const bf16*)(ws + WS_CKV), (const bf16*)(ws + WS_KVB), NKVROWS, 4096, 512, 1}; pg8::StaticOrder S; S.init(NKVROWS, 4096, G, bx);
                  pg8::EpiBf16 E{(bf16*)(ws + WS_KV), 4096, 0, 1.0f};
                  pg8::gemm_phase<pg8::EpiBf16, pg8::StaticOrder, true, true>(lds + RING_OFF, g, S, E); }
                SEAM(); } }
            if (EN_ATT && PH(pb + 4)) {
_Pragma("unroll 1") for (int rep = 0; rep < REP_ATT; ++rep) { attn_phase(lds + RING_OFF); SEAM(); } }
        }
        if (EN_G2 && PH(pb + 5)) {
_Pragma("unroll 1") for (int rep = 0; rep < REP_G2; ++rep) {
            const Ctx C = make_ctx(); const Ptrs P = make_ptrs(); unsigned char* ws = P.ws; const int G = C.G, bx = C.bx; const float* modf = (const float*)(ws + WS_MODF); (void)modf;
            const bf16* Bt = kind == 0 ? (const bf16*)(ws + WS_COUT) + (size_t)jl * DM * DM : kind == 1 ? (const bf16*)(ws + WS_GOUT) : (const bf16*)(ws + WS_WO);
            pg8::Gemm g{(const bf16*)(ws + WS_A2), Bt, NTOK, DM, DM, KREP_G2}; pg8::StaticOrder S; S.init(NTOK, DM, G, bx);
            pg8::EpiRes E{(bf16*)(ws + WS_X), rep ? (const float*)(ws + WS_CTL) : modf + (size_t)L * 5 * MODROW + 2 * DM, DM, rep ? 0 : MODROW, 1.0f / KREP_G2};
            pg8::gemm_phase<pg8::EpiRes, pg8::StaticOrder, true, true>(lds + RING_OFF, g, S, E);
            SEAM(); } }
        if (EN_NORM && PH(pb + 6)) {
_Pragma("unroll 1") for (int rep = 0; rep < REP_NORM; ++rep) { norm_phase(L, 1, false); SEAM(); } }
        if (EN_W1 && PH(pb + 7)) {
_Pragma("unroll 1") for (int rep = 0; rep < REP_W1; ++rep) {
            const Ctx C = make_ctx(); const Ptrs P = make_ptrs(); unsigned char* ws = P.ws; const int G = C.G, bx = C.bx; const float* modf = (const float*)(ws + WS_MODF); (void)modf;
            pg8::Gemm g{(const bf16*)(ws + WS_H), (const bf16*)(ws + WS_W1) + (size_t)L * DFF * DM, NTOK, DFF, DM, KREP_W1}; pg8::StaticOrder S; S.init(NTOK, DFF, G, bx);
            pg8::EpiBf16 E{(bf16*)(ws + WS_BIG), DFF, 1, 1.0f / KREP_W1};
            pg8::gemm_phase<pg8::EpiBf16, pg8::StaticOrder, true, true>(lds + RING_OFF, g, S, E);
            SEAM(); } }
        if (EN_W2 && PH(pb + 8)) {
_Pragma("unroll 1") for (int rep = 0; rep < REP_W2; ++rep) {
            const Ctx C = make_ctx(); const Ptrs P = make_ptrs(); unsigned char* ws = P.ws; const int G = C.G, bx = C.bx; const float* modf = (const float*)(ws + WS_MODF); (void)modf;
            pg8::Gemm g{(const bf16*)(ws + WS_BIG), (const bf16*)(ws + WS_W2) + (size_t)L * DM * DFF, NTOK, DM, DFF, KREP_W2}; pg8::StaticOrder S; S.init(NTOK, DM, G, bx);
            pg8::EpiRes E{(bf16*)(ws + WS_X), rep ? (const float*)(ws + WS_CTL) : modf + (size_t)L * 5 * MODROW + 5 * DM, DM, rep ? 0 : MODROW, 1.0f / KREP_W2};
            pg8::gemm_phase<pg8::EpiRes, pg8::StaticOrder, true, true>(lds + RING_OFF, g, S, E);
            SEAM(); } }
    }
    if (EN_NORM && PH(N_PHASE_IDS - 1)) final_norm_phase();
#undef PH
#undef SEAM
}

extern "C" void kernel_launch(void* const* d_in, const int* in_sizes, int n_in, void* d_out, int out_size, void* d_ws, size_t ws_size, hipStream_t stream) {
    static int grid = 0;
    if (grid == 0) {
        if (n_in != 28 || in_sizes[0] != NPROMPT * DM || (size_t)out_size != OUT_END || ws_size < WS_END) {
            fprintf(stderr, "kernel_launch: built for 28 inputs, out of %zu floats, >= %zu bytes of workspace; got n_in %d, in0 %d, out %d, ws %zu; nothing launched\n", (size_t)OUT_END, (size_t)WS_END, n_in, n_in > 0 ? in_sizes[0] : -1, out_size, ws_size); grid = -1; return; }
        int dev = 0, cus = 0, per_cu = 0;
        if (hipGetDevice(&dev) != hipSuccess || hipDeviceGetAttribute(&cus, hipDeviceAttributeMultiprocessorCount, dev) != hipSuccess) { fprintf(stderr, "kernel_launch: device query failed\n"); grid = -1; return; }
        if (hipFuncSetAttribute((const void*)mk_fwd, hipFuncAttributeMaxDynamicSharedMemorySize, LDS_BYTES) != hipSuccess) { fprintf(stderr, "kernel_launch: hipFuncSetAttribute failed\n"); grid = -1; return; }
        if (hipOccupancyMaxActiveBlocksPerMultiprocessor(&per_cu, (const void*)mk_fwd, NWAVES * 64, LDS_BYTES) != hipSuccess || per_cu < 1)
            fprintf(stderr, "kernel_launch: note: the occupancy query reports %d workgroups per CU\n", per_cu);
        (void)hipGetLastError();
        grid = cus;
    }
    if (grid < 0) return;
    if (hipMemsetAsync((char*)d_ws + WS_CTL, 0, CTL_ZERO_BYTES, stream) != hipSuccess) { fprintf(stderr, "kernel_launch: hipMemsetAsync failed\n"); return; }
    Args a{};
    for (int i = 0; i < 28; ++i) a.in[i] = (const float*)d_in[i];
    a.out = (float*)d_out; a.ws = (unsigned char*)d_ws;
#if MK_MULTI
    for (int id = 0; id < N_PHASE_IDS; ++id) {
        if (id >= 2 && id < N_PHASE_IDS - 1) { const int L = (id - 2) / 9, slot = (id - 2) % 9; if ((slot == 3 || slot == 4) && (L % 3) != 2) continue; }
        a.ph_lo = id; a.ph_hi = id + 1;
        hipLaunchKernelGGL(mk_fwd, dim3(grid), dim3(NWAVES * 64), LDS_BYTES, stream, a);
    }
#else
    a.ph_lo = 0; a.ph_hi = N_PHASE_IDS;
    hipLaunchKernelGGL(mk_fwd, dim3(grid), dim3(NWAVES * 64), LDS_BYTES, stream, a);
#endif
    const hipError_t le = hipPeekAtLastError();
    if (le != hipSuccess) fprintf(stderr, "kernel_launch: launch failed: %s\n", hipGetErrorName(le));
}
```

Baseline: 6.410 ms.

## Stage attention K/V with direct global-to-LDS loads and split K buffers

```diff
diff --git a/kernel.hip b/kernel.hip
--- a/kernel.hip
+++ b/kernel.hip
@@ -28,6 +28,25 @@
     __device__ __forceinline__ void a_ready(const Unit&) const {}
     __device__ __forceinline__ void done(const Unit&) const {}
 };
+
+struct GroupOrder {
+    int nM, nN, nwg, G, c, wgm, split, base0, base1;
+    __host__ __device__ void init(int nM_, int N, int G_, int c_, int wgm_, int split_, int base0_, int base1_) { nM = nM_; nN = N / BM; nwg = nM * nN; G = G_; c = c_; wgm = wgm_; split = split_; base0 = base0_; base1 = base1_; }
+    __host__ __device__ bool next(int i, Unit& u) const {
+        const long L = (long)i * G + c; if (L >= nwg) return false;
+        int wgid = (int)L; { const int q = nwg / NXCD, r = nwg % NXCD, xcd = wgid % NXCD, off = wgid / NXCD; wgid = (xcd < r ? xcd * (q + 1) : r * (q + 1) + (xcd - r) * q) + off; }
+        const int nig = wgm * nN, gid = wgid / nig, fm = gid * wgm, gsz = (nM - fm) < wgm ? (nM - fm) : wgm;
+        const int pl = fm + ((wgid % nig) % gsz); u.pn = (wgid % nig) / gsz; u.pm = pl < split ? base0 + pl : base1 + (pl - split); return true;
+    }
+    __device__ __forceinline__ void a_ready(const Unit&) const {}
+    __device__ __forceinline__ void done(const Unit&) const {}
+};
+#ifndef EPI_NT
+#define EPI_NT 0
+#endif
+#ifndef EPI_REP
+#define EPI_REP 1
+#endif
 __device__ __forceinline__ unsigned cvt_pk_bf16(float lo, float hi) { unsigned r; asm volatile("v_cvt_pk_bf16_f32 %0, %1, %2" : "=v"(r) : "v"(lo), "v"(hi)); return r; }
 __device__ __forceinline__ int cond_of_tile(int pm) { return pm < 32 ? 0 : 1 + ((pm - 32) >> 3); }
 
@@ -37,6 +56,8 @@
     __device__ __forceinline__ void operator()(const f32x4 (&acc)[2][2][4][2], const Unit& u, int wr, int wc, int fr, int fq) const {
         const int row0 = u.pm * BM + wr * 64 + fr, col0 = u.pn * BM + wc * 32 + 8 * fq;
         const f32x4 z4 = (f32x4){0.f, 0.f, 0.f, 0.f};
+        for (int erep = 0; erep < (act ? EPI_REP : 1); ++erep) {
+        asm volatile("" ::: "memory");
 #pragma unroll
         for (int ai = 0; ai < 2; ++ai)
 #pragma unroll
@@ -45,14 +66,15 @@
                 for (int bj = 0; bj < 2; ++bj) { f32x4 v0 = acc[ai][bj][m][0] * scale, v1 = acc[ai][bj][m][1] * scale;
                     if (act) { v0 = __builtin_elementwise_max(v0, z4); v1 = __builtin_elementwise_max(v1, z4); v0 = v0 * v0; v1 = v1 * v1; }
                     u32x4 w; w.x = cvt_pk_bf16(v0[0], v0[1]); w.y = cvt_pk_bf16(v0[2], v0[3]); w.z = cvt_pk_bf16(v1[0], v1[1]); w.w = cvt_pk_bf16(v1[2], v1[3]);
-                    *(u32x4*)(rowp + bj * HALF) = w; } }
+                    if (EPI_NT) __builtin_nontemporal_store(w, (u32x4*)(rowp + bj * HALF)); else *(u32x4*)(rowp + bj * HALF) = w; } }
+        }
     }
 };
 struct EpiRes {
     static constexpr bool PERM = true, AFTER_DRAIN = false;
-    bf16_t* X; const float* gate; int ldx; int gstride; float scale;
+    bf16_t* X; const float* gate; int ldx; int gstride; float scale; int pm0;
     __device__ __forceinline__ void operator()(const f32x4 (&acc)[2][2][4][2], const Unit& u, int wr, int wc, int fr, int fq) const {
-        const float* g = gate + (size_t)cond_of_tile(u.pm) * gstride;
+        const float* g = gate + (size_t)cond_of_tile(u.pm + pm0) * gstride;
         const int row0 = u.pm * BM + wr * 64 + fr, col0 = u.pn * BM + wc * 32 + 8 * fq;
         f32x4 gv[2][2];
 #pragma unroll
@@ -212,9 +234,11 @@
 constexpr int LDQ = 3072, LDKV = 4096, LDO = 2048, LDKPE = 64;
 constexpr float SCALE = 0.07216878364870322f;
 constexpr float THR = 8.f;
-constexpr int SHM_V = KVBLK * 128 * 2, SHM_K = KVBLK * 192 * 2;
-constexpr int OFF_V = 0, OFF_K = 2 * SHM_V, OFF_WS = OFF_K + 2 * SHM_K, LDS_BYTES = OFF_WS + NW * 64 * 4;
-#define ATT_KSWZ(row, colB) ((row) * 384 + ((colB) ^ (((row) & 7) << 4)))
+constexpr int SHM_V = KVBLK * 128 * 2, SHM_KN = KVBLK * 128 * 2, SHM_KP = KVBLK * 64 * 2;
+constexpr int NVB = 3, NKB = 2;
+constexpr int OFF_V = 0, OFF_KN = NVB * SHM_V, OFF_KP = OFF_KN + NKB * SHM_KN, OFF_WS = OFF_KP + NKB * SHM_KP, LDS_BYTES = OFF_WS + NW * 64 * 4;
+#define ATT_KNSWZ(row, colB) ((row) * 256 + ((colB) ^ (((row) & 7) << 4)))
+#define ATT_KPSWZ(row, colB) ((row) * 128 + ((colB) ^ (((row) & 7) << 4)))
 #define ATT_SBAR() __builtin_amdgcn_sched_barrier(0)
 __device__ __forceinline__ int crow(int r, int hi) { return (r & 3) + 8 * (r >> 2) + 4 * hi; }
 __device__ __forceinline__ unsigned cvtpk(float lo, float hi) { unsigned r; asm volatile("v_cvt_pk_bf16_f32 %0, %1, %2" : "=v"(r) : "v"(lo), "v"(hi)); return r; }
@@ -257,12 +281,19 @@
   ATT_PK4(p0, 0, pa0); ATT_PK4(p0, 8, pa1); ATT_PK4(p1, 0, pa2); ATT_PK4(p1, 8, pa3);
 #undef ATT_PK4
 }
-__device__ __forceinline__ void qkt(f32x16& p0, f32x16& p1, const ATT_LAS char* Ks, const bf16x8 (&qr)[12], int r32, int hi) {
+__device__ __forceinline__ void qkt(f32x16& p0, f32x16& p1, const ATT_LAS char* Kn, const ATT_LAS char* Kp, const bf16x8 (&qr)[12], int r32, int hi) {
   p0 = f32x16{}; p1 = f32x16{};
 #pragma unroll
-  for (int d0 = 0; d0 < 12; ++d0) { const int cb = (d0 * 16 + hi * 8) * 2;
-    const bf16x8 b0 = *reinterpret_cast<const ATT_LAS bf16x8*>(Ks + ATT_KSWZ(r32, cb));
-    const bf16x8 b1 = *reinterpret_cast<const ATT_LAS bf16x8*>(Ks + ATT_KSWZ(32 + r32, cb));
+  for (int d0 = 0; d0 < 8; ++d0) { const int cb = (d0 * 16 + hi * 8) * 2;
+    const bf16x8 b0 = *reinterpret_cast<const ATT_LAS bf16x8*>(Kn + ATT_KNSWZ(r32, cb));
+    const bf16x8 b1 = *reinterpret_cast<const ATT_LAS bf16x8*>(Kn + ATT_KNSWZ(32 + r32, cb));
+    p0 = __builtin_amdgcn_mfma_f32_32x32x16_bf16(b0, qr[d0], p0, 0, 0, 0);
+    p1 = __builtin_amdgcn_mfma_f32_32x32x16_bf16(b1, qr[d0], p1, 0, 0, 0);
+    if ((d0 & 3) == 3) ATT_SBAR(); }
+#pragma unroll
+  for (int d0 = 8; d0 < 12; ++d0) { const int cb = ((d0 - 8) * 16 + hi * 8) * 2;
+    const bf16x8 b0 = *reinterpret_cast<const ATT_LAS bf16x8*>(Kp + ATT_KPSWZ(r32, cb));
+    const bf16x8 b1 = *reinterpret_cast<const ATT_LAS bf16x8*>(Kp + ATT_KPSWZ(32 + r32, cb));
     p0 = __builtin_amdgcn_mfma_f32_32x32x16_bf16(b0, qr[d0], p0, 0, 0, 0);
     p1 = __builtin_amdgcn_mfma_f32_32x32x16_bf16(b1, qr[d0], p1, 0, 0, 0); }
 }
@@ -284,11 +315,65 @@
 #undef ATT_PK
 }
 
+template <int S> __device__ __forceinline__ void qkt_h(f32x16& p, const ATT_LAS char* Kn, const ATT_LAS char* Kp, const bf16x8 (&qr)[12], int r32, int hi) {
+  p = f32x16{};
+#pragma unroll
+  for (int d0 = 0; d0 < 8; ++d0) { const int cb = (d0 * 16 + hi * 8) * 2;
+    const bf16x8 b = *reinterpret_cast<const ATT_LAS bf16x8*>(Kn + ATT_KNSWZ(32 * S + r32, cb));
+    p = __builtin_amdgcn_mfma_f32_32x32x16_bf16(b, qr[d0], p, 0, 0, 0); }
+#pragma unroll
+  for (int d0 = 8; d0 < 12; ++d0) { const int cb = ((d0 - 8) * 16 + hi * 8) * 2;
+    const bf16x8 b = *reinterpret_cast<const ATT_LAS bf16x8*>(Kp + ATT_KPSWZ(32 * S + r32, cb));
+    p = __builtin_amdgcn_mfma_f32_32x32x16_bf16(b, qr[d0], p, 0, 0, 0); }
+}
+__device__ __forceinline__ void partialSM_h(f32x16& p, float& m_reg, float& alpha) {
+  constexpr float C = SCALE * 1.4426950408889634f;
+  float pmax = p[0];
+#pragma unroll
+  for (int r = 1; r < 16; ++r) pmax = fmaxf(pmax, p[r]);
+  { auto rr = __builtin_amdgcn_permlane32_swap(__float_as_uint(pmax), __float_as_uint(pmax), false, false);
+    pmax = fmaxf(__uint_as_float(rr[0]), __uint_as_float(rr[1])); }
+  float mn;
+  if (__builtin_expect(__all(pmax - m_reg <= THR / SCALE), 1)) { mn = m_reg; alpha = 1.f; }
+  else { mn = fmaxf(m_reg, pmax); alpha = __builtin_amdgcn_exp2f((m_reg - mn) * C); m_reg = mn; }
+  const float mnC = -mn * C;
+#pragma unroll
+  for (int r = 0; r < 16; ++r) p[r] = fmaf(p[r], C, mnC);
+#pragma unroll
+  for (int r = 0; r < 8; ++r) p[r] = __builtin_amdgcn_exp2f(p[r]);
+}
+__device__ __forceinline__ void finishSM_h(f32x16& p, float alpha, float& l_reg, bf16x8& pa0, bf16x8& pa1) {
+#pragma unroll
+  for (int r = 8; r < 16; ++r) p[r] = __builtin_amdgcn_exp2f(p[r]);
+  float ps = 0;
+#pragma unroll
+  for (int r = 0; r < 16; ++r) ps += p[r];
+  { auto rr = __builtin_amdgcn_permlane32_swap(__float_as_uint(ps), __float_as_uint(ps), false, false);
+    ps = __uint_as_float(rr[0]) + __uint_as_float(rr[1]); }
+  l_reg = l_reg * alpha + ps;
+#define ATT_PK4(P, BASE, OUT) do { unsigned a0 = cvtpk(P[BASE + 0], P[BASE + 1]), a1 = cvtpk(P[BASE + 2], P[BASE + 3]);   \
+    unsigned b0 = cvtpk(P[BASE + 4], P[BASE + 5]), b1 = cvtpk(P[BASE + 6], P[BASE + 7]);                              \
+    auto r0 = __builtin_amdgcn_permlane32_swap(a0, b0, false, false); auto r1 = __builtin_amdgcn_permlane32_swap(a1, b1, false, false); \
+    u32x4 w = {r0[0], r1[0], r0[1], r1[1]}; OUT = __builtin_bit_cast(bf16x8, w); } while (0)
+  ATT_PK4(p, 0, pa0); ATT_PK4(p, 8, pa1);
+#undef ATT_PK4
+}
+template <int S, int D0> __device__ __forceinline__ void pv_h_one(f32x16& od, int vb, bf16x8 pa0, bf16x8 pa1) {
+  const s16x4 l0 = tr_read<v_rd_off(D0, 2 * S, 0)>(vb), h0 = tr_read<v_rd_off(D0, 2 * S, 1)>(vb), l1 = tr_read<v_rd_off(D0, 2 * S + 1, 0)>(vb), h1 = tr_read<v_rd_off(D0, 2 * S + 1, 1)>(vb);
+  asm volatile("s_waitcnt lgkmcnt(0)" ::: "memory"); ATT_SBAR();
+#define ATT_PK(L, H) (bf16x8){L[0], L[1], L[2], L[3], H[0], H[1], H[2], H[3]}
+  od = __builtin_amdgcn_mfma_f32_32x32x16_bf16(pa0, ATT_PK(l0, h0), od, 0, 0, 0);
+  od = __builtin_amdgcn_mfma_f32_32x32x16_bf16(pa1, ATT_PK(l1, h1), od, 0, 0, 0);
+#undef ATT_PK
+}
+template <int S> __device__ __forceinline__ void pv_h(f32x16 (&o)[4], int vb, bf16x8 pa0, bf16x8 pa1) {
+  pv_h_one<S, 0>(o[0], vb, pa0, pa1); pv_h_one<S, 1>(o[1], vb, pa0, pa1); pv_h_one<S, 2>(o[2], vb, pa0, pa1); pv_h_one<S, 3>(o[3], vb, pa0, pa1);
+}
+
 __device__ __forceinline__ void attn_unit(ATT_LAS unsigned char* lds, const bf16_t* __restrict__ Q, const bf16_t* __restrict__ KV, const bf16_t* __restrict__ KPE,
                                           bf16_t* __restrict__ O, int nkeys, int rope, int t0, const float* __restrict__ ROPE) {
   int tid_l = threadIdx.x; asm volatile("" : "+v"(tid_l));
   const int tid = tid_l, wid = tid >> 6, lane = tid & 63, r32 = lane & 31, hi = lane >> 5;
-  ATT_LAS char* V_lds = (ATT_LAS char*)lds + OFF_V; ATT_LAS char* K_lds = (ATT_LAS char*)lds + OFF_K;
   ATT_LAS float* wsf = (ATT_LAS float*)((ATT_LAS char*)lds + OFF_WS) + wid * 64; ATT_LAS float* li_l = wsf; ATT_LAS float* al_l = wsf + 32;
   float m_reg = -1e30f, l_reg = 0.f; f32x16 o[4] = {}; bf16x8 qr[12];
   const bf16_t* Qw = Q + (size_t)(wid * QBLK + r32) * LDQ + hi * 8;
@@ -309,38 +394,65 @@
       qr[8 + 2 * hf] = __builtin_bit_cast(bf16x8, na); qr[9 + 2 * hf] = __builtin_bit_cast(bf16x8, nb);
     }
   }
-  const int sr = tid >> 4, sc = (tid & 15) * 8, vst0 = v_st(sr, sc), vst1 = v_st(32 + sr, sc), kr = tid >> 3, kc = (tid & 7) * 8;
+  const int widu = __builtin_amdgcn_readfirstlane(wid);
+  unsigned oKn[2], oV[2], oKp;
+#pragma unroll
+  for (int i = 0; i < 2; ++i) { const int pc = 2 * widu + i;
+    { const int row = pc * 4 + (lane >> 4), col = ((lane & 15) ^ (row & 7)) * 8; oKn[i] = (unsigned)(row * LDKV + col) * 2u; }
+    { const int st = pc * 2 + (lane >> 5), kk = ((st >> 2) << 3) | ((lane & 31) >> 2), k = (kk & ~0xC) | ((kk & 4) << 1) | ((kk & 8) >> 1), c = (st & 3) * 32 + (lane & 3) * 8; oV[i] = (unsigned)(k * LDKV + 128 + c) * 2u; } }
+  { const int row = widu * 8 + (lane >> 3), col = ((lane & 7) ^ (row & 7)) * 8; oKp = (unsigned)(row * LDKPE + col) * 2u; }
+  ATT_LAS char* V_lds = (ATT_LAS char*)lds + OFF_V; ATT_LAS char* Kn_lds = (ATT_LAS char*)lds + OFF_KN; ATT_LAS char* Kp_lds = (ATT_LAS char*)lds + OFF_KP;
   const int vb0 = (int)(unsigned)(size_t)V_lds + v_rd_base(lane);
-  bf16x8 vs0, vs1, ks0, ks1, kp0;
-#define ATT_SLOAD(k0) do { const bf16_t* kvp = KV + (size_t)((k0) + sr) * LDKV + sc; \
-    ks0 = *reinterpret_cast<const bf16x8*>(kvp); ks1 = *reinterpret_cast<const bf16x8*>(kvp + (size_t)32 * LDKV); \
-    vs0 = *reinterpret_cast<const bf16x8*>(kvp + 128); vs1 = *reinterpret_cast<const bf16x8*>(kvp + (size_t)32 * LDKV + 128); \
-    kp0 = *reinterpret_cast<const bf16x8*>(KPE + (size_t)((k0) + kr) * LDKPE + kc); } while (0)
-#define ATT_SWRITE(b) do { *reinterpret_cast<ATT_LAS bf16x8*>(V_lds + (b) * SHM_V + vst0) = vs0; *reinterpret_cast<ATT_LAS bf16x8*>(V_lds + (b) * SHM_V + vst1) = vs1; \
-    *reinterpret_cast<ATT_LAS bf16x8*>(K_lds + (b) * SHM_K + ATT_KSWZ(sr, sc * 2)) = ks0; *reinterpret_cast<ATT_LAS bf16x8*>(K_lds + (b) * SHM_K + ATT_KSWZ(32 + sr, sc * 2)) = ks1; \
-    *reinterpret_cast<ATT_LAS bf16x8*>(K_lds + (b) * SHM_K + ATT_KSWZ(kr, 256 + kc * 2)) = kp0; } while (0)
+#define ATT_DMA(t, kb, vbuf) do { const char* kvt = (const char*)KV + (size_t)(t) * (KVBLK * LDKV * 2); const char* kpt = (const char*)KPE + (size_t)(t) * (KVBLK * LDKPE * 2); \
+    _Pragma("unroll") for (int _i = 0; _i < 2; ++_i) { \
+      __builtin_amdgcn_global_load_lds((const unsigned*)(kvt + oKn[_i]), (ATT_LAS unsigned*)(Kn_lds + (kb) * SHM_KN + (2 * widu + _i) * 1024), 16, 0, 0); \
+      __builtin_amdgcn_global_load_lds((const unsigned*)(kvt + oV[_i]), (ATT_LAS unsigned*)(V_lds + (vbuf) * SHM_V + (2 * widu + _i) * 1024), 16, 0, 0); } \
+    __builtin_amdgcn_global_load_lds((const unsigned*)(kpt + oKp), (ATT_LAS unsigned*)(Kp_lds + (kb) * SHM_KP + widu * 1024), 16, 0, 0); } while (0)
+#define ATT_LANDED() do { asm volatile("s_waitcnt vmcnt(0)" ::: "memory"); __builtin_amdgcn_s_barrier(); asm volatile("" ::: "memory"); } while (0)
+#define ATT_RESC(a) do { if (__any((a) < 1.f)) { if (hi == 0) al_l[r32] = (a); asm volatile("s_waitcnt lgkmcnt(0)" ::: "memory"); \
+    _Pragma("unroll") for (int r = 0; r < 16; ++r) { const float av = al_l[crow(r, hi)]; _Pragma("unroll") for (int d = 0; d < 4; ++d) o[d][r] *= av; } } } while (0)
+#define ATT_PV(vsel) do { const int vb = vb0 + (vsel) * SHM_V; pv_one<0>(o[0], vb, pa0, pa1, pa2, pa3); pv_one<1>(o[1], vb, pa0, pa1, pa2, pa3); pv_one<2>(o[2], vb, pa0, pa1, pa2, pa3); pv_one<3>(o[3], vb, pa0, pa1, pa2, pa3); } while (0)
   const int NT = nkeys / KVBLK;
-  ATT_SLOAD(0); ATT_SWRITE(0); __syncthreads();
+#ifndef ATT_DOUBLE
+#define ATT_DOUBLE 0
+#endif
+#if ATT_DOUBLE
+  f32x16 pA, pB; float alA, alB; bf16x8 pa0, pa1;
+  ATT_DMA(0, 0, 0);
+  ATT_LANDED(); if (NT > 1) ATT_DMA(1, 1, 1);
+  qkt_h<0>(pA, Kn_lds, Kp_lds, qr, r32, hi); partialSM_h(pA, m_reg, alA); ATT_RESC(alA);
+  int kj = 0, vj = 0;
+  for (int j = 0; j < NT; ++j) {
+    const int vb = vb0 + vj * SHM_V;
+    ATT_SBAR(); qkt_h<1>(pB, Kn_lds + kj * SHM_KN, Kp_lds + kj * SHM_KP, qr, r32, hi);
+    finishSM_h(pA, alA, l_reg, pa0, pa1); ATT_SBAR();
+    pv_h<0>(o, vb, pa0, pa1); partialSM_h(pB, m_reg, alB); ATT_RESC(alB);
+    if (j + 1 < NT) {
+      const int vn = vj == 2 ? 0 : vj + 1, vnn = vn == 2 ? 0 : vn + 1;
+      ATT_LANDED(); if (j + 2 < NT) ATT_DMA(j + 2, kj, vnn);
+      ATT_SBAR(); qkt_h<0>(pA, Kn_lds + (kj ^ 1) * SHM_KN, Kp_lds + (kj ^ 1) * SHM_KP, qr, r32, hi);
+      finishSM_h(pB, alB, l_reg, pa0, pa1); ATT_SBAR();
+      pv_h<1>(o, vb, pa0, pa1); partialSM_h(pA, m_reg, alA); ATT_RESC(alA);
+      kj ^= 1; vj = vn;
+    } else {
+      finishSM_h(pB, alB, l_reg, pa0, pa1); ATT_SBAR();
+      pv_h<1>(o, vb, pa0, pa1);
+    }
+  }
+#else
+  ATT_DMA(0, 0, 0);
   for (int j = 0; j < NT; ++j) {
     const int b = j & 1;
-    if (j + 1 < NT) ATT_SLOAD((j + 1) * KVBLK);
+    ATT_LANDED(); if (j + 1 < NT) ATT_DMA(j + 1, b ^ 1, b ^ 1);
     f32x16 p0, p1; float mn, alpha; bf16x8 pa0, pa1, pa2, pa3;
-    qkt(p0, p1, K_lds + b * SHM_K, qr, r32, hi);
+    qkt(p0, p1, Kn_lds + b * SHM_KN, Kp_lds + b * SHM_KP, qr, r32, hi);
     partialSM(p0, p1, m_reg, mn, alpha);
-    if (__any(alpha < 1.f)) {
-      if (hi == 0) al_l[r32] = alpha;
-      asm volatile("s_waitcnt lgkmcnt(0)" ::: "memory");
-#pragma unroll
-      for (int r = 0; r < 16; ++r) { const float av = al_l[crow(r, hi)];
-#pragma unroll
-        for (int d = 0; d < 4; ++d) o[d][r] *= av; }
-    }
+    ATT_RESC(alpha);
     finishSM(p0, p1, alpha, l_reg, pa0, pa1, pa2, pa3); ATT_SBAR();
-    const int vb = vb0 + b * SHM_V;
-    pv_one<0>(o[0], vb, pa0, pa1, pa2, pa3); pv_one<1>(o[1], vb, pa0, pa1, pa2, pa3); pv_one<2>(o[2], vb, pa0, pa1, pa2, pa3); pv_one<3>(o[3], vb, pa0, pa1, pa2, pa3);
-    if (j + 1 < NT) ATT_SWRITE(b ^ 1);
-    __syncthreads();
+    ATT_PV(b);
   }
+#endif
+  asm volatile("s_waitcnt lgkmcnt(0)" ::: "memory"); __builtin_amdgcn_s_barrier(); asm volatile("" ::: "memory");
   if (hi == 0) li_l[r32] = l_reg;
   asm volatile("s_waitcnt lgkmcnt(0)" ::: "memory");
   bf16_t* Ow = O + (size_t)(wid * QBLK) * LDO;
@@ -350,8 +462,10 @@
     for (int d0 = 0; d0 < 4; ++d0) { const float v = o[d0][r] * rl; unsigned u = __float_as_uint(v); u += 0x7fffu + ((u >> 16) & 1u);
       Ow[(size_t)orow * LDO + d0 * 32 + r32] = (bf16_t)(u >> 16); } }
   asm volatile("s_waitcnt lgkmcnt(0)" ::: "memory");
-#undef ATT_SLOAD
-#undef ATT_SWRITE
+#undef ATT_DMA
+#undef ATT_LANDED
+#undef ATT_RESC
+#undef ATT_PV
 }
 }
 
@@ -427,17 +541,16 @@
     if ((++_sp & 255u) == 0u) { if (xb_ld(&(bar)[XB_TMO])) break; if (_sp > XB_SPIN_CAP) { atomicAdd(&(bar)[XB_TMO], 1u); break; } } } } while (0)
 
 struct XcdBarrier {
-    unsigned* bar; unsigned x;
+    unsigned* bar; unsigned x; unsigned gsize;
     volatile LAS unsigned* st;
 };
 
-__device__ __forceinline__ XcdBarrier xcd_barrier_post(unsigned* bar, volatile LAS unsigned* st) {
-    XcdBarrier b; b.bar = bar; b.x = xb_xcc_id(); b.st = st;
+__device__ __forceinline__ XcdBarrier xcd_barrier_post(unsigned* bar, volatile LAS unsigned* st, unsigned gsize) {
+    XcdBarrier b; b.bar = bar; b.x = xb_xcc_id(); b.st = st; b.gsize = gsize;
     if (threadIdx.x == 0) (void)xb_add(&bar[XB_XCNT(b.x)], 1u);
     return b;
 }
-__device__ __forceinline__ void xcd_barrier_complete(unsigned* bar, unsigned x, unsigned& nloc, unsigned& nx) {
-    const unsigned G = gridDim.x * gridDim.y * gridDim.z;
+__device__ __forceinline__ void xcd_barrier_complete(unsigned* bar, unsigned x, unsigned& nloc, unsigned& nx, const unsigned G) {
     unsigned sum, cnt, mine, sp = 0u;
     for (;;) {
         sum = 0u; cnt = 0u; mine = 0u;
@@ -457,7 +570,7 @@
         unsigned* bar = b.bar;
         __builtin_amdgcn_s_waitcnt(0);
         unsigned nloc = b.st[0], nx = b.st[1];
-        if (nloc == 0u) { xcd_barrier_complete(bar, b.x, nloc, nx); b.st[0] = nloc; b.st[1] = nx; }
+        if (nloc == 0u) { xcd_barrier_complete(bar, b.x, nloc, nx, b.gsize); b.st[0] = nloc; b.st[1] = nx; }
         const unsigned old = xb_add(&bar[XB_XSUB(b.x)], 1u);
         const unsigned gen = old / nloc;
         if (old + 1u == (gen + 1u) * nloc) {
@@ -616,33 +729,42 @@
         f32x4 wv[4][2], sv[4][2];
 #pragma unroll
         for (int j = 0; j < 4; ++j) { wv[j][0] = *(const f32x4*)(wp + 512 * j); wv[j][1] = *(const f32x4*)(wp + 512 * j + 4); sv[j][0] = *(const f32x4*)(sp + 512 * j); sv[j][1] = *(const f32x4*)(sp + 512 * j + 4); }
-        for (int rr = 0; rr < 8; ++rr) { const int row = r0 + rr;
-            f32x4 v[4][2]; float ss = 0.f;
-            if (first) { const float* src = (row < NPROMPT ? P.xp + (size_t)row * DM : P.xs + (size_t)(row - NPROMPT) * DM) + lane * 8;
-#pragma unroll
-                for (int j = 0; j < 4; ++j) { v[j][0] = *(const f32x4*)(src + 512 * j); v[j][1] = *(const f32x4*)(src + 512 * j + 4); }
-#pragma unroll
-                for (int j = 0; j < 4; ++j) { v4u o; o.x = pk2(v[j][0][0], v[j][0][1]); o.y = pk2(v[j][0][2], v[j][0][3]); o.z = pk2(v[j][1][0], v[j][1][1]); o.w = pk2(v[j][1][2], v[j][1][3]);
-                    *(v4u*)(X + (size_t)row * DM + lane * 8 + 512 * j) = o;
-                    v[j][0] = (f32x4){__uint_as_float(o.x << 16), __uint_as_float(o.x & 0xffff0000u), __uint_as_float(o.y << 16), __uint_as_float(o.y & 0xffff0000u)};
-                    v[j][1] = (f32x4){__uint_as_float(o.z << 16), __uint_as_float(o.z & 0xffff0000u), __uint_as_float(o.w << 16), __uint_as_float(o.w & 0xffff0000u)}; }
-            } else { const bf16* src = X + (size_t)row * DM + lane * 8;
-                v4u o[4];
-#pragma unroll
-                for (int j = 0; j < 4; ++j) o[j] = *(const v4u*)(src + 512 * j);
-#pragma unroll
-                for (int j = 0; j < 4; ++j) {
-                    v[j][0] = (f32x4){__uint_as_float(o[j].x << 16), __uint_as_float(o[j].x & 0xffff0000u), __uint_as_float(o[j].y << 16), __uint_as_float(o[j].y & 0xffff0000u)};
-                    v[j][1] = (f32x4){__uint_as_float(o[j].z << 16), __uint_as_float(o[j].z & 0xffff0000u), __uint_as_float(o[j].w << 16), __uint_as_float(o[j].w & 0xffff0000u)}; } }
-#pragma unroll
-            for (int j = 0; j < 4; ++j)
-#pragma unroll
-                for (int h = 0; h < 2; ++h) ss += (v[j][h][0] * v[j][h][0] + v[j][h][1] * v[j][h][1]) + (v[j][h][2] * v[j][h][2] + v[j][h][3] * v[j][h][3]);
-            const float rstd = 1.0f / sqrtf(wave_sum(ss) * (1.f / DM) + EPS);
-#pragma unroll
-            for (int j = 0; j < 4; ++j) { const f32x4 h0 = v[j][0] * rstd * wv[j][0] + sv[j][0], h1 = v[j][1] * rstd * wv[j][1] + sv[j][1];
-                v4u o; o.x = pk2(h0[0], h0[1]); o.y = pk2(h0[2], h0[3]); o.z = pk2(h1[0], h1[1]); o.w = pk2(h1[2], h1[3]);
-                *(v4u*)(H + (size_t)row * DM + lane * 8 + 512 * j) = o; }
+        for (int rr = 0; rr < 8; rr += 2) {
+            f32x4 v[2][4][2];
+            if (first) {
+#pragma unroll
+                for (int q = 0; q < 2; ++q) { const int row = r0 + rr + q; const float* src = (row < NPROMPT ? P.xp + (size_t)row * DM : P.xs + (size_t)(row - NPROMPT) * DM) + lane * 8;
+#pragma unroll
+                    for (int j = 0; j < 4; ++j) { v[q][j][0] = *(const f32x4*)(src + 512 * j); v[q][j][1] = *(const f32x4*)(src + 512 * j + 4); } }
+#pragma unroll
+                for (int q = 0; q < 2; ++q) { const int row = r0 + rr + q;
+#pragma unroll
+                    for (int j = 0; j < 4; ++j) { v4u o; o.x = pk2(v[q][j][0][0], v[q][j][0][1]); o.y = pk2(v[q][j][0][2], v[q][j][0][3]); o.z = pk2(v[q][j][1][0], v[q][j][1][1]); o.w = pk2(v[q][j][1][2], v[q][j][1][3]);
+                        *(v4u*)(X + (size_t)row * DM + lane * 8 + 512 * j) = o;
+                        v[q][j][0] = (f32x4){__uint_as_float(o.x << 16), __uint_as_float(o.x & 0xffff0000u), __uint_as_float(o.y << 16), __uint_as_float(o.y & 0xffff0000u)};
+                        v[q][j][1] = (f32x4){__uint_as_float(o.z << 16), __uint_as_float(o.z & 0xffff0000u), __uint_as_float(o.w << 16), __uint_as_float(o.w & 0xffff0000u)}; } }
+            } else { v4u o[2][4];
+#pragma unroll
+                for (int q = 0; q < 2; ++q) { const bf16* src = X + (size_t)(r0 + rr + q) * DM + lane * 8;
+#pragma unroll
+                    for (int j = 0; j < 4; ++j) o[q][j] = *(const v4u*)(src + 512 * j); }
+#pragma unroll
+                for (int q = 0; q < 2; ++q)
+#pragma unroll
+                    for (int j = 0; j < 4; ++j) {
+                        v[q][j][0] = (f32x4){__uint_as_float(o[q][j].x << 16), __uint_as_float(o[q][j].x & 0xffff0000u), __uint_as_float(o[q][j].y << 16), __uint_as_float(o[q][j].y & 0xffff0000u)};
+                        v[q][j][1] = (f32x4){__uint_as_float(o[q][j].z << 16), __uint_as_float(o[q][j].z & 0xffff0000u), __uint_as_float(o[q][j].w << 16), __uint_as_float(o[q][j].w & 0xffff0000u)}; } }
+#pragma unroll
+            for (int q = 0; q < 2; ++q) { const int row = r0 + rr + q; float ss = 0.f;
+#pragma unroll
+                for (int j = 0; j < 4; ++j)
+#pragma unroll
+                    for (int h = 0; h < 2; ++h) ss += (v[q][j][h][0] * v[q][j][h][0] + v[q][j][h][1] * v[q][j][h][1]) + (v[q][j][h][2] * v[q][j][h][2] + v[q][j][h][3] * v[q][j][h][3]);
+                const float rstd = 1.0f / sqrtf(wave_sum(ss) * (1.f / DM) + EPS);
+#pragma unroll
+                for (int j = 0; j < 4; ++j) { const f32x4 h0 = v[q][j][0] * rstd * wv[j][0] + sv[j][0], h1 = v[q][j][1] * rstd * wv[j][1] + sv[j][1];
+                    v4u o; o.x = pk2(h0[0], h0[1]); o.y = pk2(h0[2], h0[3]); o.z = pk2(h1[0], h1[1]); o.w = pk2(h1[2], h1[3]);
+                    *(v4u*)(H + (size_t)row * DM + lane * 8 + 512 * j) = o; } }
         }
     }
 }
@@ -794,6 +916,15 @@
     }
 }
 
+#ifndef MLP_SPLIT
+#define MLP_SPLIT 1
+#endif
+#ifndef GEMM_ALIGN
+#define GEMM_ALIGN 1
+#endif
+#ifndef GEMM_SP2
+#define GEMM_SP2 1
+#endif
 #ifndef KREP_G1
 #define KREP_G1 1
 #endif
@@ -868,7 +999,7 @@
     unsigned char* ws0 = args.ws;
     if (tid < 4) ((LAS unsigned*)(lds + MISC_OFF))[tid] = 0u;
     __syncthreads();
-    XcdBarrier bar = xcd_barrier_post((unsigned*)(ws0 + WS_CTL) + CW_BAR, (volatile LAS unsigned*)(lds + MISC_OFF));
+    XcdBarrier bar = xcd_barrier_post((unsigned*)(ws0 + WS_CTL) + CW_BAR, (volatile LAS unsigned*)(lds + MISC_OFF), gridDim.x);
     const int lo = args.ph_lo, hi = args.ph_hi; const bool fused = (hi - lo) > 1;
 #define PH(id) (lo <= (id) && (id) < hi)
 #define SEAM() do { if (fused) xcd_barrier(bar); } while (0)
@@ -889,7 +1020,7 @@
             const int N = kind == 0 ? 6144 : kind == 1 ? 4096 : 1280;
             pg8::Gemm g{(const bf16*)(ws + WS_H), Bt, NTOK, N, DM, KREP_G1}; pg8::StaticOrder S; S.init(NTOK, N, G, bx);
             pg8::EpiBf16 E{(bf16*)(ws + WS_BIG), N, 0, 1.0f / KREP_G1};
-            pg8::gemm_phase<pg8::EpiBf16, pg8::StaticOrder, true, true>(lds + RING_OFF, g, S, E);
+            pg8::gemm_phase<pg8::EpiBf16, pg8::StaticOrder, GEMM_ALIGN, GEMM_SP2>(lds + RING_OFF, g, S, E);
             SEAM(); } }
         if (EN_THIN && PH(pb + 2)) {
 _Pragma("unroll 1") for (int rep = 0; rep < REP_THIN; ++rep) {
@@ -903,10 +1034,10 @@
                 const Ctx C = make_ctx(); const Ptrs P = make_ptrs(); unsigned char* ws = P.ws; const int G = C.G, bx = C.bx; const float* modf = (const float*)(ws + WS_MODF); (void)modf;
                 { pg8::Gemm g{(const bf16*)(ws + WS_QAN), (const bf16*)(ws + WS_QB), NTOK, 3072, 512, 1}; pg8::StaticOrder S; S.init(NTOK, 3072, G, bx);
                   pg8::EpiBf16 E{(bf16*)(ws + WS_Q), 3072, 0, 1.0f};
-                  pg8::gemm_phase<pg8::EpiBf16, pg8::StaticOrder, true, true>(lds + RING_OFF, g, S, E); }
+                  pg8::gemm_phase<pg8::EpiBf16, pg8::StaticOrder, GEMM_ALIGN, GEMM_SP2>(lds + RING_OFF, g, S, E); }
                 { pg8::Gemm g{(const bf16*)(ws + WS_CKV), (const bf16*)(ws + WS_KVB), NKVROWS, 4096, 512, 1}; pg8::StaticOrder S; S.init(NKVROWS, 4096, G, bx);
                   pg8::EpiBf16 E{(bf16*)(ws + WS_KV), 4096, 0, 1.0f};
-                  pg8::gemm_phase<pg8::EpiBf16, pg8::StaticOrder, true, true>(lds + RING_OFF, g, S, E); }
+                  pg8::gemm_phase<pg8::EpiBf16, pg8::StaticOrder, GEMM_ALIGN, GEMM_SP2>(lds + RING_OFF, g, S, E); }
                 SEAM(); } }
             if (EN_ATT && PH(pb + 4)) {
 _Pragma("unroll 1") for (int rep = 0; rep < REP_ATT; ++rep) { attn_phase(lds + RING_OFF); SEAM(); } }
@@ -916,25 +1047,29 @@
             const Ctx C = make_ctx(); const Ptrs P = make_ptrs(); unsigned char* ws = P.ws; const int G = C.G, bx = C.bx; const float* modf = (const float*)(ws + WS_MODF); (void)modf;
             const bf16* Bt = kind == 0 ? (const bf16*)(ws + WS_COUT) + (size_t)jl * DM * DM : kind == 1 ? (const bf16*)(ws + WS_GOUT) : (const bf16*)(ws + WS_WO);
             pg8::Gemm g{(const bf16*)(ws + WS_A2), Bt, NTOK, DM, DM, KREP_G2}; pg8::StaticOrder S; S.init(NTOK, DM, G, bx);
-            pg8::EpiRes E{(bf16*)(ws + WS_X), rep ? (const float*)(ws + WS_CTL) : modf + (size_t)L * 5 * MODROW + 2 * DM, DM, rep ? 0 : MODROW, 1.0f / KREP_G2};
-            pg8::gemm_phase<pg8::EpiRes, pg8::StaticOrder, true, true>(lds + RING_OFF, g, S, E);
+            pg8::EpiRes E{(bf16*)(ws + WS_X), rep ? (const float*)(ws + WS_CTL) : modf + (size_t)L * 5 * MODROW + 2 * DM, DM, rep ? 0 : MODROW, 1.0f / KREP_G2, 0};
+            pg8::gemm_phase<pg8::EpiRes, pg8::StaticOrder, GEMM_ALIGN, GEMM_SP2>(lds + RING_OFF, g, S, E);
             SEAM(); } }
         if (EN_NORM && PH(pb + 6)) {
 _Pragma("unroll 1") for (int rep = 0; rep < REP_NORM; ++rep) { norm_phase(L, 1, false); SEAM(); } }
+        for (int hb = 0; hb < MLP_SPLIT; ++hb) {
         if (EN_W1 && PH(pb + 7)) {
 _Pragma("unroll 1") for (int rep = 0; rep < REP_W1; ++rep) {
-            const Ctx C = make_ctx(); const Ptrs P = make_ptrs(); unsigned char* ws = P.ws; const int G = C.G, bx = C.bx; const float* modf = (const float*)(ws + WS_MODF); (void)modf;
-            pg8::Gemm g{(const bf16*)(ws + WS_H), (const bf16*)(ws + WS_W1) + (size_t)L * DFF * DM, NTOK, DFF, DM, KREP_W1}; pg8::StaticOrder S; S.init(NTOK, DFF, G, bx);
+            const Ctx C = make_ctx(); const Ptrs P = make_ptrs(); unsigned char* ws = P.ws; const int G = C.G, bx = C.bx;
+            constexpr int MS = NTOK / MLP_SPLIT;
+            pg8::Gemm g{(const bf16*)(ws + WS_H) + (size_t)hb * MS * DM, (const bf16*)(ws + WS_W1) + (size_t)L * DFF * DM, MS, DFF, DM, KREP_W1}; pg8::StaticOrder S; S.init(MS, DFF, G, bx);
             pg8::EpiBf16 E{(bf16*)(ws + WS_BIG), DFF, 1, 1.0f / KREP_W1};
-            pg8::gemm_phase<pg8::EpiBf16, pg8::StaticOrder, true, true>(lds + RING_OFF, g, S, E);
+            pg8::gemm_phase<pg8::EpiBf16, pg8::StaticOrder, GEMM_ALIGN, GEMM_SP2>(lds + RING_OFF, g, S, E);
             SEAM(); } }
         if (EN_W2 && PH(pb + 8)) {
 _Pragma("unroll 1") for (int rep = 0; rep < REP_W2; ++rep) {
-            const Ctx C = make_ctx(); const Ptrs P = make_ptrs(); unsigned char* ws = P.ws; const int G = C.G, bx = C.bx; const float* modf = (const float*)(ws + WS_MODF); (void)modf;
-            pg8::Gemm g{(const bf16*)(ws + WS_BIG), (const bf16*)(ws + WS_W2) + (size_t)L * DM * DFF, NTOK, DM, DFF, KREP_W2}; pg8::StaticOrder S; S.init(NTOK, DM, G, bx);
-            pg8::EpiRes E{(bf16*)(ws + WS_X), rep ? (const float*)(ws + WS_CTL) : modf + (size_t)L * 5 * MODROW + 5 * DM, DM, rep ? 0 : MODROW, 1.0f / KREP_W2};
-            pg8::gemm_phase<pg8::EpiRes, pg8::StaticOrder, true, true>(lds + RING_OFF, g, S, E);
+            const Ctx C = make_ctx(); const Ptrs P = make_ptrs(); unsigned char* ws = P.ws; const int G = C.G, bx = C.bx; const float* modf = (const float*)(ws + WS_MODF);
+            constexpr int MS = NTOK / MLP_SPLIT;
+            pg8::Gemm g{(const bf16*)(ws + WS_BIG), (const bf16*)(ws + WS_W2) + (size_t)L * DM * DFF, MS, DM, DFF, KREP_W2}; pg8::StaticOrder S; S.init(MS, DM, G, bx);
+            pg8::EpiRes E{(bf16*)(ws + WS_X) + (size_t)hb * MS * DM, rep ? (const float*)(ws + WS_CTL) : modf + (size_t)L * 5 * MODROW + 5 * DM, DM, rep ? 0 : MODROW, 1.0f / KREP_W2, hb * (MS / 256)};
+            pg8::gemm_phase<pg8::EpiRes, pg8::StaticOrder, GEMM_ALIGN, GEMM_SP2>(lds + RING_OFF, g, S, E);
             SEAM(); } }
+        }
     }
     if (EN_NORM && PH(N_PHASE_IDS - 1)) final_norm_phase();
 #undef PH
```

New measurement: 6.406 ms. No clear change (-0.0%).
